# Kernel tuning notes

Measured on AMD Instinct MI355X. Metric: run time of the kernel, lower is better.

The kernel has to match this reference:

```python
"""Two layers of a hybrid parallel-branch backbone for a diffusion / flow-matching generator.

Inputs:
  x      (BATCH, SEQ, D_MODEL)      noisy latent tokens on a flattened grid of width GRID_W
  c      (BATCH, D_MODEL)           per-sample conditioning vector (timestep + pooled condition)
  ctx    (BATCH, CTX_LEN, D_MODEL)  context tokens, an un-noised prefix sharing the trunk weights
  c_ctx  (D_MODEL,)                 learned constant modulation vector for context tokens
  per-layer parameters stacked on a leading DEPTH axis.
Output:
  (BATCH, SEQ, D_MODEL) latent stream after DEPTH layers.

Each layer: adaLN(RMSNorm(.)) -> ONE combined input projection whose columns are split among
  A: differential attention (4 heads, QK-norm, 2-D axial rotary on latent tokens)
  B: FNet-style 2-D Fourier mixing per channel group (+ per-group linear map)
  C: gMLP spatial gating unit over 128-token chunks (bidirectional, per head group)
each branch times SiLU(gate path), projected to D_MODEL, merged by per-channel sigmoid gates
computed from the input, then ONE output projection and an adaLN-gated residual.
"""
import math
import jax, jax.numpy as jnp
from jax import lax

D_MODEL = 1024
BATCH = 2
SEQ = 8192
DEPTH = 2

CTX_LEN = 256
GRID_W = 64

A_HEADS = 4
A_QK_DIM = 64
A_V_DIM = 2 * A_QK_DIM
A_WIDTH = A_HEADS * A_V_DIM
B_GROUPS = 4
B_GROUP_DIM = 64
B_WIDTH = B_GROUPS * B_GROUP_DIM
C_GROUPS = 4
C_GROUP_DIM = 64
C_WIDTH = C_GROUPS * C_GROUP_DIM
CHUNK = 128

N_BRANCH = 3
Q_BLOCK = 128
ROPE_BASE = 10000.0
AXIS_DIM = A_QK_DIM // 2
EPS = 1e-6

OFF_Q = 0
OFF_K = OFF_Q + A_WIDTH
OFF_V = OFF_K + A_WIDTH
OFF_F = OFF_V + A_WIDTH
OFF_U = OFF_F + B_WIDTH
OFF_VC = OFF_U + C_WIDTH
OFF_GATE = OFF_VC + C_WIDTH
GATE_WIDTH = A_WIDTH + B_WIDTH + C_WIDTH
OFF_MERGE = OFF_GATE + GATE_WIDTH
IN_WIDTH = OFF_MERGE + N_BRANCH * D_MODEL


def rms_norm(x, g):
    xf = x.astype(jnp.float32)
    y = xf * lax.rsqrt(jnp.mean(xf * xf, axis=-1, keepdims=True) + EPS)
    return (y * g.astype(jnp.float32)).astype(x.dtype)


def axial_rope_tables(n_tok):
    n_rows = n_tok // GRID_W
    row = jnp.repeat(jnp.arange(n_rows), GRID_W).astype(jnp.float32)
    col = jnp.tile(jnp.arange(GRID_W), n_rows).astype(jnp.float32)
    freqs = ROPE_BASE ** (-jnp.arange(0, AXIS_DIM, 2, dtype=jnp.float32) / AXIS_DIM)
    ang_r = row[:, None] * freqs
    ang_c = col[:, None] * freqs
    ang = jnp.concatenate([ang_r, ang_r, ang_c, ang_c], axis=-1)
    return jnp.cos(ang), jnp.sin(ang)


def rotate_half_axial(x):
    xs = x.reshape(x.shape[:-1] + (2, 2, AXIS_DIM // 2))
    x1, x2 = xs[..., 0, :], xs[..., 1, :]
    return jnp.stack([-x2, x1], axis=-2).reshape(x.shape)


def apply_rope(t, cos, sin):
    cos = cos[None, :, None, None, :].astype(t.dtype)
    sin = sin[None, :, None, None, :].astype(t.dtype)
    return t * cos + rotate_half_axial(t) * sin


def diff_attend(q, k, v, lam):
    s = jnp.einsum('bqhcd,bkhcd->bhcqk', q, k).astype(jnp.float32) * (A_QK_DIM ** -0.5)
    a = jax.nn.softmax(s, axis=-1)
    w = a[:, :, 0] - lam * a[:, :, 1]
    return jnp.einsum('bhqk,bkhe->bqhe', w.astype(v.dtype), v)


def blocked_latent_attention(q, k, v, lam):
    b, n = q.shape[:2]
    qb = q.reshape(b, n // Q_BLOCK, Q_BLOCK, A_HEADS, 2, A_QK_DIM).swapaxes(0, 1)
    ob = lax.map(lambda blk: diff_attend(blk, k, v, lam), qb)
    return ob.swapaxes(0, 1).reshape(b, n, A_HEADS, A_V_DIM)


def fourier_mix(f, w_f, b_f):
    b, n, _ = f.shape
    fg = f.reshape(b, n, B_GROUPS, B_GROUP_DIM).astype(jnp.float32)
    fr = jnp.fft.fft2(fg, axes=(1, 3), norm="ortho").real.astype(f.dtype)
    y = jnp.einsum('bngc,gcd->bngd', fr, w_f) + b_f
    return y.reshape(b, n, B_WIDTH)


def chunk_sgu(u, vc, ln_g, ln_b, w_s, b_s):
    b, n, _ = vc.shape
    vf = vc.astype(jnp.float32)
    mu = jnp.mean(vf, axis=-1, keepdims=True)
    var = jnp.mean(jnp.square(vf - mu), axis=-1, keepdims=True)
    vn = ((vf - mu) * lax.rsqrt(var + EPS) * ln_g.astype(jnp.float32)
          + ln_b.astype(jnp.float32)).astype(vc.dtype)
    vn = vn.reshape(b, n // CHUNK, CHUNK, C_GROUPS, C_GROUP_DIM)
    s = jnp.einsum('gpq,bnqgc->bnpgc', w_s, vn) + b_s.T[:, :, None]
    return u * s.reshape(b, n, C_WIDTH)


def merge_branches(p, o_a, w_f, b_f, ln_g, ln_b, w_s, b_s, w_br_a, w_br_b, w_br_c, w_out):
    o_b = fourier_mix(p[..., OFF_F:OFF_U], w_f, b_f)
    o_c = chunk_sgu(p[..., OFF_U:OFF_VC], p[..., OFF_VC:OFF_GATE], ln_g, ln_b, w_s, b_s)
    gate = jax.nn.silu(p[..., OFF_GATE:OFF_MERGE])
    ya = (o_a * gate[..., :A_WIDTH]) @ w_br_a
    yb = (o_b * gate[..., A_WIDTH:A_WIDTH + B_WIDTH]) @ w_br_b
    yc = (o_c * gate[..., A_WIDTH + B_WIDTH:]) @ w_br_c
    m = jax.nn.sigmoid(p[..., OFF_MERGE:])
    y = (m[..., :D_MODEL] * ya + m[..., D_MODEL:2 * D_MODEL] * yb
         + m[..., 2 * D_MODEL:] * yc)
    return y @ w_out


def setup_inputs(seed: int = 0) -> dict:
    key = jax.random.key(seed)
    ks = jax.random.split(key, 28)
    L, D = DEPTH, D_MODEL

    def nrm(k, shape, scale):
        return jax.random.normal(k, shape, jnp.float32) * scale

    return {
        "x": nrm(ks[0], (BATCH, SEQ, D), 1.0),
        "c": nrm(ks[1], (BATCH, D), 1.0),
        "ctx": nrm(ks[2], (BATCH, CTX_LEN, D), 1.0),
        "c_ctx": nrm(ks[3], (D,), 1.0),
        "w_ada": nrm(ks[4], (L, D, 3 * D), 0.5 * D ** -0.5),
        "b_ada": nrm(ks[5], (L, 3 * D), 0.02),
        "g_norm": 1.0 + nrm(ks[6], (L, D), 0.02),
        "w_in": nrm(ks[7], (L, D, IN_WIDTH), D ** -0.5),
        "g_q": 1.0 + nrm(ks[8], (L, A_QK_DIM), 0.02),
        "g_k": 1.0 + nrm(ks[9], (L, A_QK_DIM), 0.02),
        "lam_q1": nrm(ks[10], (L, A_QK_DIM), 0.1),
        "lam_k1": nrm(ks[11], (L, A_QK_DIM), 0.1),
        "lam_q2": nrm(ks[12], (L, A_QK_DIM), 0.1),
        "lam_k2": nrm(ks[13], (L, A_QK_DIM), 0.1),
        "g_sub": 1.0 + nrm(ks[14], (L, A_V_DIM), 0.02),
        "w_f": nrm(ks[15], (L, B_GROUPS, B_GROUP_DIM, B_GROUP_DIM), B_GROUP_DIM ** -0.5),
        "b_f": nrm(ks[16], (L, B_GROUPS, B_GROUP_DIM), 0.02),
        "ln_g": 1.0 + nrm(ks[17], (L, C_WIDTH), 0.02),
        "ln_b": nrm(ks[18], (L, C_WIDTH), 0.02),
        "w_s": nrm(ks[19], (L, C_GROUPS, CHUNK, CHUNK), CHUNK ** -0.5),
        "b_s": 1.0 + nrm(ks[20], (L, C_GROUPS, CHUNK), 0.02),
        "w_br_a": nrm(ks[21], (L, A_WIDTH, D), A_WIDTH ** -0.5),
        "w_br_b": nrm(ks[22], (L, B_WIDTH, D), B_WIDTH ** -0.5),
        "w_br_c": nrm(ks[23], (L, C_WIDTH, D), C_WIDTH ** -0.5),
        "w_out": nrm(ks[24], (L, D, D), D ** -0.5),
    }


def reference(x, c, ctx, c_ctx, w_ada, b_ada, g_norm, w_in, g_q, g_k,
              lam_q1, lam_k1, lam_q2, lam_k2, g_sub, w_f, b_f, ln_g, ln_b,
              w_s, b_s, w_br_a, w_br_b, w_br_c, w_out):
    b, n, _ = x.shape
    n_ctx = ctx.shape[1]
    cos, sin = axial_rope_tables(n)
    for l in range(DEPTH):
        last = l == DEPTH - 1
        lam_init = 0.8 - 0.6 * math.exp(-0.3 * l)
        lam = (jnp.exp(jnp.sum(lam_q1[l].astype(jnp.float32) * lam_k1[l].astype(jnp.float32)))
               - jnp.exp(jnp.sum(lam_q2[l].astype(jnp.float32) * lam_k2[l].astype(jnp.float32)))
               + lam_init)

        shift, scale, gate = jnp.split(jax.nn.silu(c) @ w_ada[l] + b_ada[l], 3, axis=-1)
        shift_c, scale_c, gate_c = jnp.split(jax.nn.silu(c_ctx) @ w_ada[l] + b_ada[l], 3, axis=-1)
        h = rms_norm(x, g_norm[l]) * (1.0 + scale[:, None, :]) + shift[:, None, :]
        h_ctx = rms_norm(ctx, g_norm[l]) * (1.0 + scale_c) + shift_c

        if last:
            kv_ctx = h_ctx @ w_in[l][:, OFF_K:OFF_F]
        else:
            p_ctx = h_ctx @ w_in[l]
            kv_ctx = p_ctx[..., OFF_K:OFF_F]
        k_ctx = rms_norm(kv_ctx[..., :A_WIDTH].reshape(b, n_ctx, A_HEADS, 2, A_QK_DIM), g_k[l])
        v_ctx = kv_ctx[..., A_WIDTH:].reshape(b, n_ctx, A_HEADS, A_V_DIM)

        p = h @ w_in[l]
        q = apply_rope(rms_norm(p[..., OFF_Q:OFF_K].reshape(b, n, A_HEADS, 2, A_QK_DIM), g_q[l]), cos, sin)
        k = apply_rope(rms_norm(p[..., OFF_K:OFF_V].reshape(b, n, A_HEADS, 2, A_QK_DIM), g_k[l]), cos, sin)
        v = p[..., OFF_V:OFF_F].reshape(b, n, A_HEADS, A_V_DIM)
        k_all = jnp.concatenate([k, k_ctx], axis=1)
        v_all = jnp.concatenate([v, v_ctx], axis=1)
        o_a = blocked_latent_attention(q, k_all, v_all, lam)
        o_a = (rms_norm(o_a, g_sub[l]) * (1.0 - lam_init)).reshape(b, n, A_WIDTH)
        out = merge_branches(p, o_a, w_f[l], b_f[l], ln_g[l], ln_b[l], w_s[l], b_s[l],
                             w_br_a[l], w_br_b[l], w_br_c[l], w_out[l])

        if not last:
            q_c = rms_norm(p_ctx[..., OFF_Q:OFF_K].reshape(b, n_ctx, A_HEADS, 2, A_QK_DIM), g_q[l])
            o_ac = diff_attend(q_c, k_ctx, v_ctx, lam)
            o_ac = (rms_norm(o_ac, g_sub[l]) * (1.0 - lam_init)).reshape(b, n_ctx, A_WIDTH)
            out_c = merge_branches(p_ctx, o_ac, w_f[l], b_f[l], ln_g[l], ln_b[l], w_s[l], b_s[l],
                                   w_br_a[l], w_br_b[l], w_br_c[l], w_out[l])
            ctx = ctx + gate_c * out_c

        x = x + gate[:, None, :] * out
    return x
```

## Files before the change

kernel.hip:

```cpp
#include <hip/hip_runtime.h>
#include <cstdio>
#include <cstdint>

#ifndef MK_N_LAUNCHES
#define MK_N_LAUNCHES 1
#endif

#define LAS __attribute__((address_space(3)))
#define GAS __attribute__((address_space(1)))
typedef unsigned short bf16_t;
typedef short bf16x8 __attribute__((ext_vector_type(8)));
typedef short s16x4 __attribute__((ext_vector_type(4)));
typedef float f32x4 __attribute__((ext_vector_type(4)));
typedef float f32x2 __attribute__((ext_vector_type(2)));
typedef float f32x16 __attribute__((ext_vector_type(16)));
typedef unsigned u32x4 __attribute__((ext_vector_type(4)));
typedef unsigned u32x2 __attribute__((ext_vector_type(2)));

constexpr int DM = 1024, BATCH = 2, SEQ = 8192, NCTX = 256, DEPTH = 2;
constexpr int MLAT = BATCH * SEQ, MCTX = BATCH * NCTX, MT = MLAT + MCTX;
constexpr int NKEY = SEQ + NCTX, NKT = NKEY / 64;
constexpr int INW = 6400;
constexpr int OFF_Q = 0, OFF_K = 512, OFF_V = 1024, OFF_F = 1536, OFF_U = 1792, OFF_VC = 2048, OFF_GATE = 2304, OFF_MERGE = 3328;
constexpr int NPHYS = 6656;
constexpr float EPS = 1e-6f;
constexpr float QSCALE = 0.125f * 1.4426950408889634f;

constexpr size_t KiB = 1024, MiB = 1u << 20;
constexpr size_t WS_CTL = 0, CTL_ZERO_BYTES = 64 * KiB;
constexpr size_t WS_MODP = 1 * MiB;
constexpr size_t WS_MODF = WS_MODP + 2304 * KiB;
constexpr size_t WS_ROPE = WS_MODF + 72 * KiB;
constexpr size_t WS_TW = WS_ROPE + 16 * KiB;
constexpr size_t WS_LAM = WS_TW + 64 * KiB;
constexpr size_t WS_C128 = WS_LAM + 1 * KiB;
constexpr size_t WS_S128 = WS_C128 + 32 * KiB;
constexpr size_t WS_T64 = WS_S128 + 32 * KiB;
constexpr size_t WS_TC256 = WS_T64 + 16 * KiB;
constexpr size_t WS_WSIMG = WS_TC256 + 256 * KiB;
constexpr size_t WS_SMALL_END = WS_WSIMG + 256 * KiB;
static_assert(WS_SMALL_END <= 5 * MiB, "small tables");
constexpr size_t WS_WIN = 5 * MiB;
constexpr size_t WS_WBR = 31 * MiB;
constexpr size_t WS_WOUT = 35 * MiB;
constexpr size_t WS_CTX1 = 39 * MiB;
constexpr size_t WS_H = 41 * MiB;
constexpr size_t WS_A = 74 * MiB;
constexpr size_t WS_R = 107 * MiB;
constexpr size_t SZ_QG = (size_t)MT * 512 * 2, SZ_KIMG = (size_t)BATCH * 4 * NKT * 16384, SZ_Z2 = (size_t)MT * 512 * 2, SZ_UG = (size_t)MT * 256 * 2, SZ_GS = (size_t)MT * 768 * 2;
constexpr size_t WS_QG = WS_R, WS_KIMG = WS_QG + SZ_QG, WS_VIMG = WS_KIMG + SZ_KIMG, WS_Z2 = WS_VIMG + SZ_KIMG, WS_UG = WS_Z2 + SZ_Z2, WS_VC = WS_UG + SZ_UG, WS_GS = WS_VC + SZ_UG;
constexpr size_t WS_MS = WS_R;
constexpr size_t WS_END = WS_GS + SZ_GS;
constexpr size_t WS_MSC = 224 * MiB;
static_assert(WS_R + (size_t)MT * 3072 * 2 <= 256 * MiB && WS_END <= WS_MSC && WS_MSC + (size_t)MCTX * 3072 * 2 <= 256 * MiB, "d_ws map");

__device__ __forceinline__ unsigned f2bf(float f) { unsigned u = __builtin_bit_cast(unsigned, f); return (u + 0x7fffu + ((u >> 16) & 1u)) >> 16; }
__device__ __forceinline__ unsigned pk2(float lo, float hi) { return f2bf(lo) | (f2bf(hi) << 16); }
__device__ __forceinline__ unsigned cvt_pk_bf16(float lo, float hi) { unsigned r; asm volatile("v_cvt_pk_bf16_f32 %0, %1, %2" : "=v"(r) : "v"(lo), "v"(hi)); return r; }
__device__ __forceinline__ float bf2f(unsigned short v) { return __builtin_bit_cast(float, (unsigned)v << 16); }
__device__ __forceinline__ float bflo(unsigned w) { return __builtin_bit_cast(float, w << 16); }
__device__ __forceinline__ float bfhi(unsigned w) { return __builtin_bit_cast(float, w & 0xffff0000u); }
__device__ __forceinline__ float fast_sigmoid(float x) { return __builtin_amdgcn_rcpf(1.0f + __builtin_amdgcn_exp2f(-1.4426950408889634f * x)); }
__device__ __forceinline__ float fast_silu(float x) { return x * fast_sigmoid(x); }
__device__ __forceinline__ int crow(int r, int hi) { return (r & 3) + 8 * (r >> 2) + 4 * hi; }
__host__ __device__ __forceinline__ int perm32(int rho) { const int n = rho >> 4, i = rho & 15; return 8 * (i >> 2) + 4 * n + (i & 3); }
__host__ __device__ __forceinline__ int invperm32(int c) { return 16 * ((c >> 2) & 1) + 4 * (c >> 3) + (c & 3); }
#define LDS_WAIT() asm volatile("s_waitcnt lgkmcnt(0)" ::: "memory")
#define VM_WAIT() asm volatile("s_waitcnt vmcnt(0)" ::: "memory")

namespace pg8 {
constexpr int BM = 256, BK = 64, HALF = 128, HTB = HALF * BK * 2  , STAGE_BYTES = 8 * HTB;
__host__ __device__ __forceinline__ int lds_byte(int r, int c) { const int st = (r >> 4) * 2 + (c >> 5), rr = r & 15, cc = c & 31, ob = rr * 64 + cc * 2; return st * 1024 + (ob ^ (((ob >> 9) & 1) << 5)); }
__host__ __device__ __forceinline__ void stage_rc(int b, int& R, int& C) { const int st = b / 1024, sb = b % 1024, swz = sb ^ (((sb >> 9) & 1) << 5); R = (st >> 1) * 16 + swz / 64; C = (st & 1) * 32 + (swz % 64) / 2; }

struct Unit { int pm, pn, seg; };
struct Gemm { const bf16_t* A; const bf16_t* Bt; int lda, ldb; int k0_0, k0_1, k0_2; int nt_0, nt_1, nt_2; };

template <class Epi, class Sched, bool ALIGN_EPI = false, bool SP2 = false>
__device__ __forceinline__ void gemm_phase(LAS unsigned char* lds, const Gemm g, const Sched& S, const Epi& E, const int tid) {
    const int wid = __builtin_amdgcn_readfirstlane(tid >> 6), lane = tid & 63, wr = wid >> 2, wc = wid & 3, fr = lane & 15, fq = lane >> 4;
    unsigned voffA[2], voffB[2];
#pragma unroll
    for (int i = 0; i < 2; ++i) { int R, C; stage_rc(tid * 16 + i * 8192, R, C); voffA[i] = (unsigned)(R * g.lda + C) * 2u; voffB[i] = (unsigned)(R * g.ldb + C) * 2u; }
    const size_t kstep = (size_t)(BK * 2);
    const size_t hstepA = (size_t)HALF * g.lda * 2, hstepB = (size_t)HALF * g.ldb * 2;
    const size_t tstepA = 2 * hstepA, tstepB = 2 * hstepB;
    const unsigned ldsw = (unsigned)wid * 1024u;
    const int aoff = lds_byte(wr * 64 + fr, fq * 8), boff = lds_byte(wc * 32 + fr, fq * 8);
#define PG8_SA(b, h) (((b) * 2 + (h)) * HTB)
#define PG8_SB(b, h) ((4 + (b) * 2 + (h)) * HTB)
#define PG8_STAGE(bufoff, gbase, voff) do { _Pragma("unroll") for (int _i = 0; _i < 2; ++_i) \
        __builtin_amdgcn_global_load_lds((const unsigned*)((const char*)(gbase) + (voff)[_i]), (LAS unsigned*)(lds + (bufoff) + ldsw + _i * 8192), 16, 0, 0); } while (0)
#define PG8_LDA(dst, b, h) do { _Pragma("unroll") for (int m = 0; m < 4; ++m) _Pragma("unroll") for (int k = 0; k < 2; ++k) dst[m][k] = *(const LAS bf16x8*)(lds + PG8_SA(b, h) + aoff + m * 2048 + k * 1024); } while (0)
#define PG8_LDB(dst, b, h) do { _Pragma("unroll") for (int n = 0; n < 2; ++n) _Pragma("unroll") for (int k = 0; k < 2; ++k) dst[n][k] = *(const LAS bf16x8*)(lds + PG8_SB(b, h) + boff + n * 2048 + k * 1024); } while (0)
#define PG8_MMA(ai, bj, At, Bt) do { __builtin_amdgcn_s_setprio(1); _Pragma("unroll") for (int m = 0; m < 4; ++m) _Pragma("unroll") for (int n = 0; n < 2; ++n) _Pragma("unroll") for (int k = 0; k < 2; ++k) \
        acc[ai][bj][m][n] = __builtin_amdgcn_mfma_f32_16x16x32_bf16(Bt[n][k], At[m][k], acc[ai][bj][m][n], 0, 0, 0); __builtin_amdgcn_s_setprio(0); } while (0)
#define PG8_WAIT_V(n) asm volatile("s_waitcnt vmcnt(" #n ")" ::: "memory")
#define PG8_WAIT_L(n) asm volatile("s_waitcnt lgkmcnt(" #n ")" ::: "memory")
#define PG8_BAR __builtin_amdgcn_s_barrier()
#define PG8_SCHED __builtin_amdgcn_sched_barrier(0)
#define PG8_K0(u) ((u).seg == 0 ? g.k0_0 : ((u).seg == 1 ? g.k0_1 : g.k0_2))
#define PG8_NT(u) ((u).seg == 0 ? g.nt_0 : ((u).seg == 1 ? g.nt_1 : g.nt_2))
#define PG8_UA(u) ((const char*)g.A + (size_t)(u).pm * tstepA + (size_t)PG8_K0(u) * 2)
#define PG8_UB(u) ((const char*)g.Bt + (size_t)(u).pn * tstepB + (size_t)PG8_K0(u) * 2)
    Unit cur, nxt; int ui = 0;
    if (!S.next(0, cur)) return;
    f32x4 acc[2][2][4][2];
#pragma unroll
    for (int a = 0; a < 2; ++a)
#pragma unroll
        for (int b = 0; b < 2; ++b)
#pragma unroll
            for (int m = 0; m < 4; ++m)
#pragma unroll
                for (int n = 0; n < 2; ++n) acc[a][b][m][n] = (f32x4){0.f, 0.f, 0.f, 0.f};
    bf16x8 At[4][2], B0[2][2], B1[2][2];
    const char* cA = PG8_UA(cur); const char* cB = PG8_UB(cur); int nt = PG8_NT(cur);
    if constexpr (SP2) {
        PG8_STAGE(PG8_SB(0, 0), cB, voffB); PG8_STAGE(PG8_SB(0, 1), cB + hstepB, voffB); PG8_STAGE(PG8_SA(0, 0), cA, voffA); PG8_STAGE(PG8_SA(0, 1), cA + hstepA, voffA);
        if (wr == 1) PG8_BAR;
        PG8_WAIT_V(2); PG8_BAR;
        PG8_STAGE(PG8_SB(1, 0), cB + kstep, voffB); PG8_STAGE(PG8_SA(1, 0), cA + kstep, voffA); PG8_STAGE(PG8_SB(1, 1), cB + hstepB + kstep, voffB);
        PG8_WAIT_V(6); PG8_BAR;
    } else {
        PG8_STAGE(PG8_SB(0, 0), cB, voffB); PG8_STAGE(PG8_SA(0, 0), cA, voffA); PG8_STAGE(PG8_SB(0, 1), cB + hstepB, voffB); PG8_STAGE(PG8_SA(0, 1), cA + hstepA, voffA);
        if (wr == 1) PG8_BAR;
        PG8_WAIT_V(4); PG8_BAR;
        PG8_STAGE(PG8_SB(1, 0), cB + kstep, voffB); PG8_STAGE(PG8_SA(1, 0), cA + kstep, voffA); PG8_STAGE(PG8_SB(1, 1), cB + hstepB + kstep, voffB);
        PG8_WAIT_V(6); PG8_BAR;
    }
    for (;;) {
        const bool has_next = S.next(ui + 1, nxt);
        const char* nA = has_next ? PG8_UA(nxt) : cA; const char* nB = has_next ? PG8_UB(nxt) : cB;
        for (int t = 0; t < nt; t += 2) {
            const bool last = (t == nt - 2);
            const char* a1 = cA + (size_t)(t + 1) * kstep;
            const char* a2 = last ? nA : cA + (size_t)(t + 2) * kstep; const char* b2 = last ? nB : cB + (size_t)(t + 2) * kstep;
            const char* a3 = a2 + kstep; const char* b3 = b2 + kstep;
            if constexpr (SP2) {
            PG8_LDB(B0, 0, 0); PG8_LDB(B1, 0, 1); PG8_SCHED; PG8_LDA(At, 0, 0); PG8_STAGE(PG8_SA(1, 1), a1 + hstepA, voffA);
            PG8_WAIT_V(8); PG8_WAIT_L(0); PG8_BAR; PG8_MMA(0, 0, At, B0); PG8_MMA(0, 1, At, B1); PG8_BAR; PG8_SCHED;
            PG8_LDA(At, 0, 1); PG8_STAGE(PG8_SB(0, 0), b2, voffB); PG8_STAGE(PG8_SB(0, 1), b2 + hstepB, voffB); PG8_STAGE(PG8_SA(0, 0), a2, voffA);
            PG8_WAIT_V(8); PG8_WAIT_L(0); PG8_BAR; PG8_MMA(1, 0, At, B0); PG8_MMA(1, 1, At, B1); PG8_BAR; PG8_SCHED;
            PG8_LDB(B0, 1, 0); PG8_LDB(B1, 1, 1); PG8_SCHED; PG8_LDA(At, 1, 0); PG8_STAGE(PG8_SA(0, 1), a2 + hstepA, voffA);
            PG8_WAIT_V(8); PG8_WAIT_L(0); PG8_BAR; PG8_MMA(0, 0, At, B0); PG8_MMA(0, 1, At, B1); PG8_BAR; PG8_SCHED;
            PG8_LDA(At, 1, 1); PG8_STAGE(PG8_SB(1, 0), b3, voffB); PG8_STAGE(PG8_SB(1, 1), b3 + hstepB, voffB); PG8_STAGE(PG8_SA(1, 0), a3, voffA);
            PG8_WAIT_V(8); PG8_WAIT_L(0); PG8_BAR; PG8_MMA(1, 0, At, B0); PG8_MMA(1, 1, At, B1); PG8_BAR; PG8_SCHED;
            } else {
            PG8_LDB(B0, 0, 0); PG8_SCHED; PG8_LDA(At, 0, 0); PG8_STAGE(PG8_SA(1, 1), a1 + hstepA, voffA);
            PG8_WAIT_L(8); PG8_BAR; PG8_WAIT_L(0); PG8_MMA(0, 0, At, B0); PG8_BAR; PG8_SCHED;
            PG8_LDB(B1, 0, 1); PG8_STAGE(PG8_SB(0, 0), b2, voffB);
            PG8_BAR; PG8_WAIT_L(0); PG8_MMA(0, 1, At, B1); PG8_BAR;
            PG8_LDA(At, 0, 1); PG8_STAGE(PG8_SA(0, 0), a2, voffA);
            PG8_BAR; PG8_WAIT_L(0); PG8_MMA(1, 0, At, B0); PG8_BAR; PG8_SCHED;
            PG8_STAGE(PG8_SB(0, 1), b2 + hstepB, voffB);
            PG8_WAIT_V(6); PG8_BAR; PG8_MMA(1, 1, At, B1); PG8_BAR;
            PG8_LDB(B0, 1, 0); PG8_SCHED; PG8_LDA(At, 1, 0); PG8_STAGE(PG8_SA(0, 1), a2 + hstepA, voffA);
            PG8_WAIT_L(8); PG8_BAR; PG8_WAIT_L(0); PG8_MMA(0, 0, At, B0); PG8_BAR; PG8_SCHED;
            PG8_LDB(B1, 1, 1); PG8_STAGE(PG8_SB(1, 0), b3, voffB);
            PG8_BAR; PG8_WAIT_L(0); PG8_MMA(0, 1, At, B1); PG8_BAR;
            PG8_LDA(At, 1, 1); PG8_STAGE(PG8_SA(1, 0), a3, voffA);
            PG8_BAR; PG8_WAIT_L(0); PG8_MMA(1, 0, At, B0); PG8_BAR; PG8_SCHED;
            PG8_STAGE(PG8_SB(1, 1), b3 + hstepB, voffB);
            PG8_WAIT_V(6); PG8_BAR; PG8_MMA(1, 1, At, B1); PG8_BAR;
            }
        }
        if constexpr (ALIGN_EPI) { if (wr == 0) PG8_BAR; }
        E(acc, cur, wr, wc, fr, fq);
        if (!has_next) break;
#pragma unroll
        for (int a = 0; a < 2; ++a)
#pragma unroll
            for (int b = 0; b < 2; ++b)
#pragma unroll
                for (int m = 0; m < 4; ++m)
#pragma unroll
                    for (int n = 0; n < 2; ++n) acc[a][b][m][n] = (f32x4){0.f, 0.f, 0.f, 0.f};
        cur = nxt; cA = nA; cB = nB; nt = PG8_NT(cur); ++ui;
        if constexpr (ALIGN_EPI) { if (wr == 1) PG8_BAR; }
    }
    PG8_WAIT_V(0);
    if constexpr (!ALIGN_EPI) { if (wr == 0) PG8_BAR; }
    PG8_BAR;
#undef PG8_SA
#undef PG8_SB
#undef PG8_STAGE
#undef PG8_LDA
#undef PG8_LDB
#undef PG8_MMA
#undef PG8_WAIT_V
#undef PG8_WAIT_L
#undef PG8_BAR
#undef PG8_SCHED
#undef PG8_K0
#undef PG8_NT
#undef PG8_UA
#undef PG8_UB
}
}

#define XB_TMO      128
#define XB_XCNT(j)  (256  + 64 * (j))
#define XB_XSUB(j)  (1280 + 64 * (j))
#define XB_XGEN(j)  (2304 + 64 * (j))
#define XB_TOP      3328
#define XB_TOPGEN   3392
#define XCD_BAR_WORDS 3456
#define XB_SPIN_CAP (1u << 18)
__device__ __forceinline__ unsigned xb_ld(unsigned* p)              { return __hip_atomic_load(p, __ATOMIC_RELAXED, __HIP_MEMORY_SCOPE_AGENT); }
__device__ __forceinline__ unsigned xb_add(unsigned* p, unsigned v) { return __hip_atomic_fetch_add(p, v, __ATOMIC_RELAXED, __HIP_MEMORY_SCOPE_AGENT); }
__device__ __forceinline__ unsigned xb_xcc_id() { return (unsigned)__builtin_amdgcn_s_getreg((3 << 11) | 20) & 0xFu; }
#define XB_SPIN(cond, bar) do { unsigned _sp = 0; while (cond) { __builtin_amdgcn_s_sleep(1); \
    if ((++_sp & 255u) == 0u) { if (xb_ld(&(bar)[XB_TMO])) break; if (_sp > XB_SPIN_CAP) { atomicAdd(&(bar)[XB_TMO], 1u); break; } } } } while (0)
struct XcdBarrier { unsigned* bar; unsigned x; volatile LAS unsigned* st; };
__device__ __forceinline__ XcdBarrier xcd_barrier_post(unsigned* bar, volatile LAS unsigned* st) {
    XcdBarrier b; b.bar = bar; b.x = xb_xcc_id(); b.st = st;
    if (threadIdx.x == 0) (void)xb_add(&bar[XB_XCNT(b.x)], 1u);
    return b;
}
__device__ __forceinline__ void xcd_barrier_complete(unsigned* bar, unsigned x, unsigned& nloc, unsigned& nx) {
    const unsigned G = gridDim.x * gridDim.y * gridDim.z;
    unsigned sum, cnt, mine, sp = 0u;
    for (;;) {
        sum = 0u; cnt = 0u; mine = 0u;
#pragma unroll
        for (unsigned j = 0; j < 16; ++j) { const unsigned c = xb_ld(&bar[XB_XCNT(j)]); sum += c; cnt += (c > 0u) ? 1u : 0u; mine = (j == x) ? c : mine; }
        if (sum == G) break;
        __builtin_amdgcn_s_sleep(1);
        if ((++sp & 255u) == 0u) { if (xb_ld(&bar[XB_TMO])) break; if (sp > XB_SPIN_CAP) { atomicAdd(&bar[XB_TMO], 1u); break; } }
    }
    nloc = mine > 0u ? mine : 1u; nx = cnt > 0u ? cnt : 1u;
}
__device__ __forceinline__ void xcd_barrier(const XcdBarrier& b) {
    asm volatile("s_waitcnt vmcnt(0)" ::: "memory");
    __syncthreads();
    if (threadIdx.x == 0) {
        unsigned* bar = b.bar;
        __builtin_amdgcn_s_waitcnt(0);
        unsigned nloc = b.st[0], nx = b.st[1];
        if (nloc == 0u) { xcd_barrier_complete(bar, b.x, nloc, nx); b.st[0] = nloc; b.st[1] = nx; }
        const unsigned old = xb_add(&bar[XB_XSUB(b.x)], 1u);
        const unsigned gen = old / nloc;
        if (old + 1u == (gen + 1u) * nloc) {
            __builtin_amdgcn_fence(__ATOMIC_RELEASE, "agent");
            asm volatile("s_waitcnt vmcnt(0)" ::: "memory");
            const unsigned og = xb_add(&bar[XB_TOP], 1u);
            const unsigned tg = og / nx;
            if (og + 1u == (tg + 1u) * nx) xb_add(&bar[XB_TOPGEN], 1u);
            else XB_SPIN(xb_ld(&bar[XB_TOPGEN]) == tg, bar);
            __builtin_amdgcn_fence(__ATOMIC_ACQUIRE, "agent");
            xb_add(&bar[XB_XGEN(b.x)], 1u);
            asm volatile("s_waitcnt vmcnt(0)" ::: "memory");
        } else {
            XB_SPIN(xb_ld(&bar[XB_XGEN(b.x)]) == gen, bar);
            __builtin_amdgcn_fence(__ATOMIC_ACQUIRE, "agent");
            asm volatile("s_waitcnt vmcnt(0)" ::: "memory");
        }
    }
    __syncthreads();
}

constexpr int NWAVES = 8, NTHREADS = 512, GRID = 256;
constexpr int LDS_BYTES = 147456;
constexpr int MISC_OFF = 131072 + 320;
constexpr int CW_BAR = 4096;

struct Args {
    const float* in[25];
    float* out; unsigned char* ws;
    int ph_lo, ph_hi;
};

struct Frame {
    LAS unsigned char* lds;
    int tid, lane, wave, vcu;
    const float* const* in;
    float* out; unsigned char* ws;
};
enum { I_X = 0, I_C, I_CTX, I_CCTX, I_WADA, I_BADA, I_GNORM, I_WIN, I_GQ, I_GK, I_LQ1, I_LK1, I_LQ2, I_LK2, I_GSUB, I_WF, I_BF, I_LNG, I_LNB, I_WS, I_BS, I_WBRA, I_WBRB, I_WBRC, I_WOUT };

__device__ __forceinline__ void transpose_item(const float* W, int ldw, int k0, int lcol0, bool perm, bf16_t* dst, int ldd, int prow0, int dcol0, LAS float* scr, int lane) {
#pragma unroll 8
    for (int i = 0; i < 32; ++i) { const int kk = 2 * i + (lane >> 5); scr[kk * 33 + (lane & 31)] = W[(size_t)(k0 + kk) * ldw + lcol0 + (lane & 31)]; }
    LDS_WAIT(); asm volatile("" ::: "memory");
    const int c = lane & 7;
#pragma unroll
    for (int j = 0; j < 4; ++j) { const int n = (lane >> 3) + 8 * j; const int jn = perm ? perm32(n) : n; const LAS float* s = scr + (8 * c) * 33 + jn;
        u32x4 o; o.x = pk2(s[0 * 33], s[1 * 33]); o.y = pk2(s[2 * 33], s[3 * 33]); o.z = pk2(s[4 * 33], s[5 * 33]); o.w = pk2(s[6 * 33], s[7 * 33]);
        *(GAS u32x4*)(dst + (size_t)(prow0 + n) * ldd + dcol0 + k0 + 8 * c) = o; }
    LDS_WAIT(); asm volatile("" ::: "memory");
}
__device__ __forceinline__ bool win_block_map(int pb, int& lcol, bool& perm) {
    const int tile = pb >> 3, w = pb & 7, bj = w >> 2, wc = w & 3;
    if (tile < 2) { lcol = OFF_Q + (4 * (tile & 1) + wc) * 64 + 32 * bj; perm = false; return true; }
    if (tile < 4) { lcol = OFF_K + (4 * (tile & 1) + wc) * 64 + 32 * bj; perm = false; return true; }
    perm = true;
    if (tile < 6) { lcol = OFF_V + 256 * (tile - 4) + 32 * w; return true; }
    if (tile < 8) return false;
    if (tile < 10) { lcol = (bj == 0 ? OFF_U : OFF_GATE + 768) + 128 * (tile - 8) + 32 * wc; return true; }
    if (tile == 10) { lcol = OFF_VC + 32 * w; return true; }
    if (tile < 14) { lcol = OFF_GATE + 256 * (tile - 11) + 32 * w; return true; }
    lcol = OFF_MERGE + 256 * (tile - 14) + 32 * w; return true;
}
__device__ __forceinline__ float cos2pi(int a, int n) { return cospif(2.0f * (float)a / (float)n); }
__device__ __forceinline__ float sin2pi(int a, int n) { return sinpif(2.0f * (float)a / (float)n); }

__device__ __forceinline__ void ph0_prologue(const Args& a, LAS unsigned char* lds, int tid, int lane, int wave, int vcu, int pmask) {
    unsigned char* ws = a.ws;
    const int gw = vcu * NWAVES + wave, NGW = GRID * NWAVES;
    const int gt = vcu * NTHREADS + tid, NGT = GRID * NTHREADS;
    if (pmask & 1) {
        LAS float* scr = (LAS float*)(lds + wave * 16384);
        constexpr int I_WIN_N = DEPTH * 208 * 16;
        constexpr int I_BR_N = DEPTH * 32 * 16;
        constexpr int I_OUT_N = DEPTH * 32 * 16;
        for (int it = gw; it < I_WIN_N + I_BR_N + I_OUT_N; it += NGW) {
            int r = it;
            if (r < I_WIN_N) {
                const int l = r / (208 * 16), q = r % (208 * 16), pb = q >> 4, kb = q & 15; int lcol; bool perm;
                if (!win_block_map(pb, lcol, perm)) continue;
                transpose_item(a.in[I_WIN] + (size_t)l * DM * INW, INW, 64 * kb, lcol, perm, (bf16_t*)(ws + WS_WIN) + (size_t)l * NPHYS * DM, DM, 32 * pb, 0, scr, lane);
                continue;
            }
            r -= I_WIN_N;
            if (r < I_BR_N) {
                const int l = r / 512, q = r % 512, pb = q >> 4, kb = q & 15;
                const float* W; int ksrc;
                if (kb < 8) { W = a.in[I_WBRA] + (size_t)l * 512 * DM; ksrc = 64 * kb; } else if (kb < 12) { W = a.in[I_WBRB] + (size_t)l * 256 * DM; ksrc = 64 * (kb - 8); } else { W = a.in[I_WBRC] + (size_t)l * 256 * DM; ksrc = 64 * (kb - 12); }
                transpose_item(W, DM, ksrc, 32 * pb, true, (bf16_t*)(ws + WS_WBR) + (size_t)l * DM * DM, DM, 32 * pb, 64 * kb - ksrc, scr, lane);
                continue;
            }
            r -= I_BR_N;
            { const int l = r / 512, q = r % 512, pb = q >> 4, kb = q & 15;
              transpose_item(a.in[I_WOUT] + (size_t)l * DM * DM, DM, 64 * kb, 32 * pb, false, (bf16_t*)(ws + WS_WOUT) + (size_t)l * DM * DM, DM, 32 * pb, 0, scr, lane); }
        }
    }
    __syncthreads();
    if (pmask & 2) {
        LAS float* Wb = (LAS float*)lds;
        LAS float* TR = Wb + 64 * 65;
        LAS float* Tt = TR + 64 * 128;
        LAS float* Wf = Tt + 64 * 132;
        for (int it = vcu; it < DEPTH * 4 * 16; it += GRID) {
            const int l = it / 64, g = (it >> 4) & 3, kb = it & 15;
            const float* win = a.in[I_WIN] + (size_t)l * DM * INW; const float* wf = a.in[I_WF] + (size_t)(l * 4 + g) * 64 * 64;
            for (int e = tid; e < 4096; e += NTHREADS) { const int r = e >> 6, c = e & 63; Wb[r * 65 + c] = win[(size_t)(64 * kb + r) * INW + OFF_F + 64 * g + c]; Wf[e] = wf[e]; }
            for (int e = tid; e < 64 * 128; e += NTHREADS) { const int c = e >> 7, ri = (e >> 6) & 1, cp = e & 63; const int ph = (c * cp) & 63; TR[e] = ri ? -sin2pi(ph, 64) : cos2pi(ph, 64); }
            __syncthreads();
            const int tk = tid >> 5, tn = tid & 31;
            { f32x4 acc[4];
#pragma unroll
              for (int i = 0; i < 4; ++i) acc[i] = (f32x4){0.f, 0.f, 0.f, 0.f};
#pragma unroll 4
              for (int c = 0; c < 64; ++c) { const f32x4 bv = *(const LAS f32x4*)(TR + c * 128 + 4 * tn);
#pragma unroll
                  for (int i = 0; i < 4; ++i) acc[i] += bv * Wb[(4 * tk + i) * 65 + c]; }
#pragma unroll
              for (int i = 0; i < 4; ++i) *(LAS f32x4*)(Tt + (4 * tk + i) * 132 + 4 * tn) = acc[i]; }
            __syncthreads();
            { const int ri = tn >> 4, td = tn & 15;
              f32x4 acc[4];
#pragma unroll
              for (int i = 0; i < 4; ++i) acc[i] = (f32x4){0.f, 0.f, 0.f, 0.f};
#pragma unroll 4
              for (int cp = 0; cp < 64; ++cp) { const f32x4 bv = *(const LAS f32x4*)(Wf + cp * 64 + 4 * td);
#pragma unroll
                  for (int i = 0; i < 4; ++i) acc[i] += bv * Tt[(4 * tk + i) * 132 + ri * 64 + cp]; }
              bf16_t* dst = (bf16_t*)(ws + WS_WIN) + (size_t)l * NPHYS * DM;
#pragma unroll
              for (int e = 0; e < 4; ++e) { const int ch = 64 * g + 4 * td + e, prow = 6 * 256 + ri * 256 + (ch & ~31) + invperm32(ch & 31);
                  u32x2 w; w.x = pk2(acc[0][e], acc[1][e]); w.y = pk2(acc[2][e], acc[3][e]);
                  *(u32x2*)(dst + (size_t)prow * DM + 64 * kb + 4 * tk) = w; } }
            __syncthreads();
        }
    }
    if (pmask & 4) {
        float* ropec = (float*)(ws + WS_ROPE); float* ropes = ropec + 2048;
        for (int e = gt; e < 2048; e += NGT) { const int pos = e >> 4, f = e & 15; const float freq = powf(10000.0f, -(float)(2 * f) / 32.0f); const float ang = (float)pos * freq; ropec[e] = cosf(ang); ropes[e] = sinf(ang); }
        f32x2* tw = (f32x2*)(ws + WS_TW);
        for (int e = gt; e < 8192; e += NGT) tw[e] = (f32x2){cos2pi(e, 8192), sin2pi(e, 8192)};
        bf16_t* c128 = (bf16_t*)(ws + WS_C128); bf16_t* s128 = (bf16_t*)(ws + WS_S128);
        for (int e = gt; e < 4 * 8 * 64 * 8; e += NGT) { const int j = e & 7, ln = (e >> 3) & 63, s = (e >> 9) & 7, mb = e >> 12; const int row = 32 * mb + (ln & 31), k = 16 * s + 8 * (j >> 2) + 4 * (ln >> 5) + (j & 3);
            const int ph = (row * k) & 127; c128[e] = (bf16_t)f2bf(cos2pi(ph, 128)); s128[e] = (bf16_t)f2bf(sin2pi(ph, 128)); }
        bf16_t* t64 = (bf16_t*)(ws + WS_T64);
        for (int e = gt; e < 2 * 8 * 64 * 8; e += NGT) { const int j = e & 7, ln = (e >> 3) & 63, s = (e >> 9) & 7, mb = e >> 12; const int row = 32 * mb + (ln & 31), k = 16 * s + 8 * (j >> 2) + 4 * (ln >> 5) + (j & 3);
            const int ri = k >> 6, c = k & 63, ph = (row * c) & 63; t64[e] = (bf16_t)f2bf(ri ? sin2pi(ph, 64) : cos2pi(ph, 64)); }
        bf16_t* tc256 = (bf16_t*)(ws + WS_TC256);
        for (int e = gt; e < 8 * 32 * 64 * 8; e += NGT) { const int j = e & 7, ln = (e >> 3) & 63, s = (e >> 9) & 31, mb = e >> 14; const int row = 32 * mb + (ln & 31), k = 16 * s + 8 * (j >> 2) + 4 * (ln >> 5) + (j & 3);
            const int ri = k >> 8, n = k & 255, ph = (row * n) & 255; tc256[e] = (bf16_t)f2bf(ri ? sin2pi(ph, 256) : cos2pi(ph, 256)); }
        bf16_t* wsimg = (bf16_t*)(ws + WS_WSIMG);
        for (int e = gt; e < DEPTH * 4 * 4 * 8 * 64 * 8; e += NGT) { const int j = e & 7, ln = (e >> 3) & 63, s = (e >> 9) & 7, mb = (e >> 12) & 3, lg = e >> 14; const int row = 32 * mb + (ln & 31), k = 16 * s + 8 * (j >> 2) + 4 * (ln >> 5) + (j & 3);
            wsimg[e] = (bf16_t)f2bf(a.in[I_WS][(size_t)lg * 128 * 128 + row * 128 + k]); }
        if (gt < DEPTH) { const int l = gt; float s1 = 0.f, s2 = 0.f;
            for (int i = 0; i < 64; ++i) { s1 += a.in[I_LQ1][l * 64 + i] * a.in[I_LK1][l * 64 + i]; s2 += a.in[I_LQ2][l * 64 + i] * a.in[I_LK2][l * 64 + i]; }
            const float lam_init = 0.8f - 0.6f * expf(-0.3f * (float)l);
            float* lam = (float*)(ws + WS_LAM); lam[2 * l] = expf(s1) - expf(s2) + lam_init; lam[2 * l + 1] = 1.0f - lam_init; }
    }
    if (pmask & 8) {
        float* part = (float*)(ws + WS_MODP);
        for (int it = gw; it < DEPTH * 12 * 32; it += NGW) {
            const int l = it / 384, q = it % 384, cc = q >> 5, kc = q & 31; const int col = 256 * cc + 4 * lane;
            const float* w = a.in[I_WADA] + (size_t)l * DM * 3072 + col;
            f32x4 s0 = {0.f, 0.f, 0.f, 0.f}, s1 = s0, s2 = s0;
#pragma unroll 8
            for (int kk = 0; kk < 32; ++kk) { const int k = 32 * kc + kk; const f32x4 wv = *(const f32x4*)(w + (size_t)k * 3072);
                const float a0 = fast_silu(a.in[I_C][k]), a1 = fast_silu(a.in[I_C][DM + k]), a2 = fast_silu(a.in[I_CCTX][k]);
                s0 += wv * a0; s1 += wv * a1; s2 += wv * a2; }
            float* p = part + ((size_t)(l * 32 + kc) * 3) * 3072 + col;
            *(f32x4*)(p) = s0; *(f32x4*)(p + 3072) = s1; *(f32x4*)(p + 2 * 3072) = s2;
        }
    }
}

__device__ __forceinline__ void prepass(const Args& a, int l, LAS unsigned char* lds, int tid, int lane, int wave, int vcu) {
    unsigned char* ws = a.ws;
    const float* part = (const float*)(ws + WS_MODP); float* modf = (float*)(ws + WS_MODF);
    if (l == 0) {
        if (tid < 72) { const int o = vcu * 72 + tid; const int ll = o / 9216, rj = o % 9216, r = rj / 3072, j = rj % 3072; float s = a.in[I_BADA][ll * 3072 + j];
#pragma unroll 4
            for (int kc = 0; kc < 32; ++kc) s += part[((size_t)(ll * 32 + kc) * 3 + r) * 3072 + j];
            modf[o] = s; }
    }
    const int row0 = vcu * 66, row1 = row0 + 66;
    LAS float* coef = (LAS float*)lds;
    for (int r = 0; r < 3; ++r) {
        const int lo = r == 0 ? 0 : (r == 1 ? SEQ : MLAT), hi = r == 0 ? SEQ : (r == 1 ? MLAT : MT);
        if (row1 <= lo || row0 >= hi) continue;
        for (int k = tid; k < DM; k += NTHREADS) {
            float sh, sc;
            if (l == 0) { sh = a.in[I_BADA][k]; sc = a.in[I_BADA][DM + k];
#pragma unroll 4
                for (int kc = 0; kc < 32; ++kc) { const float* p = part + ((size_t)(kc) * 3 + r) * 3072; sh += p[k]; sc += p[DM + k]; } }
            else { sh = modf[(size_t)(l * 3 + r) * 3072 + k]; sc = modf[(size_t)(l * 3 + r) * 3072 + DM + k]; }
            coef[(r * 2) * DM + k] = a.in[I_GNORM][l * DM + k] * (1.0f + sc); coef[(r * 2 + 1) * DM + k] = sh;
        }
    }
    __syncthreads();
    const float* xlat = l == 0 ? a.in[I_X] : a.out; const float* xctx = l == 0 ? a.in[I_CTX] : (const float*)(ws + WS_CTX1);
    bf16_t* H = (bf16_t*)(ws + WS_H);
    for (int m = row0 + wave; m < row1; m += NWAVES) {
        const int r = m < SEQ ? 0 : (m < MLAT ? 1 : 2);
        const float* xrow = m < MLAT ? xlat + (size_t)m * DM : xctx + (size_t)(m - MLAT) * DM;
        const GAS f32x4* xr = (const GAS f32x4*)xrow + lane;
        f32x4 v[4]; float s2 = 0.f;
#pragma unroll
        for (int j = 0; j < 4; ++j) { v[j] = xr[64 * j]; s2 += (v[j].x * v[j].x + v[j].y * v[j].y) + (v[j].z * v[j].z + v[j].w * v[j].w); }
#pragma unroll
        for (int o = 1; o < 64; o <<= 1) s2 += __shfl_xor(s2, o);
        const float rstd = rsqrtf(s2 * (1.0f / DM) + EPS);
        GAS u32x2* o8 = (GAS u32x2*)(H + (size_t)m * DM) + lane;
#pragma unroll
        for (int j = 0; j < 4; ++j) { const f32x4 ga = *(const LAS f32x4*)(coef + (r * 2) * DM + 256 * j + 4 * lane), sh = *(const LAS f32x4*)(coef + (r * 2 + 1) * DM + 256 * j + 4 * lane);
            const f32x4 h = v[j] * rstd * ga + sh; u32x2 w; w.x = pk2(h.x, h.y); w.y = pk2(h.z, h.w); o8[64 * j] = w; }
    }
    __syncthreads();
}

struct TileSched {
    int x, c, pn0, npn, nseg, nctx, cpn0, cnpn;
    __device__ __forceinline__ bool next(int i, pg8::Unit& u) const {
        const int ti = i / nseg; u.seg = i - ti * nseg;
        const int j = ti * 32 + c;
        if (j < 8 * npn) { u.pm = 8 * x + (j & 7); u.pn = pn0 + (j >> 3); return true; }
        const int id = (j - 8 * npn) * 8 + x;
        if (id < nctx) { u.pm = 64 + (id & 1); u.pn = cpn0 + (id >> 1); return true; }
        return false;
    }
};

struct EpiIn {
    unsigned char* ws; const float* gq; const float* gk; const float* ropec; const float* ropes;
    __device__ __forceinline__ void operator()(const f32x4 (&acc)[2][2][4][2], const pg8::Unit& u, int wr, int wc, int fr, int fq) const {
        const bool ctx = u.pm >= 64; const int b = ctx ? u.pm - 64 : (u.pm >> 5);
        const int rbase = u.pm * 256 + wr * 64 + fr;
        const int pn = u.pn;
        if (pn < 4) {
            const bool isK = pn >= 2; const int gi = 4 * (pn & 1) + wc, h = gi >> 1, comp = gi & 1;
            const float* gsrc = isK ? gk : gq;
            f32x4 gv[2][2];
#pragma unroll
            for (int bj = 0; bj < 2; ++bj)
#pragma unroll
                for (int n = 0; n < 2; ++n) gv[bj][n] = *(const f32x4*)(gsrc + 32 * bj + 16 * n + 4 * fq);
#pragma unroll
            for (int ai = 0; ai < 2; ++ai)
#pragma unroll
                for (int m = 0; m < 4; ++m) {
                    const int row = rbase + ai * 128 + m * 16;
                    f32x4 v[2][2]; float ss = 0.f;
#pragma unroll
                    for (int bj = 0; bj < 2; ++bj)
#pragma unroll
                        for (int n = 0; n < 2; ++n) { v[bj][n] = acc[ai][bj][m][n]; ss += (v[bj][n].x * v[bj][n].x + v[bj][n].y * v[bj][n].y) + (v[bj][n].z * v[bj][n].z + v[bj][n].w * v[bj][n].w); }
                    ss += __shfl_xor(ss, 16); ss += __shfl_xor(ss, 32);
                    const float rstd = rsqrtf(ss * (1.0f / 64.0f) + EPS);
#pragma unroll
                    for (int bj = 0; bj < 2; ++bj)
#pragma unroll
                        for (int n = 0; n < 2; ++n) v[bj][n] = v[bj][n] * rstd * gv[bj][n];
                    int kx;
                    if (!ctx) { const int ntok = row - b * SEQ; kx = ntok;
#pragma unroll
                        for (int bj = 0; bj < 2; ++bj) { const int pos = bj == 0 ? (ntok >> 6) : (ntok & 63);
                            const f32x4 c4 = *(const f32x4*)(ropec + pos * 16 + 4 * fq), s4 = *(const f32x4*)(ropes + pos * 16 + 4 * fq);
                            const f32x4 x1 = v[bj][0], x2 = v[bj][1]; v[bj][0] = x1 * c4 - x2 * s4; v[bj][1] = x2 * c4 + x1 * s4; } }
                    else kx = SEQ + (row - MLAT - b * NCTX);
#pragma unroll
                    for (int bj = 0; bj < 2; ++bj) {
                        f32x4 p0 = v[bj][0], p1 = v[bj][1];
                        if (!isK) { p0 = p0 * QSCALE; p1 = p1 * QSCALE; }
                        u32x4 w; w.x = cvt_pk_bf16(p0.x, p0.y); w.y = cvt_pk_bf16(p0.z, p0.w); w.z = cvt_pk_bf16(p1.x, p1.y); w.w = cvt_pk_bf16(p1.z, p1.w);
                        if (!isK) *(u32x4*)((bf16_t*)(ws + WS_QG) + ((size_t)row * 4 + h) * 128 + comp * 64 + (bj * 4 + fq) * 8) = w;
                        else *(u32x4*)(ws + WS_KIMG + ((size_t)((b * 4 + h) * NKT + (kx >> 6)) * 16 + comp * 8 + bj * 4 + fq) * 1024 + (kx & 63) * 16) = w;
                    }
                }
            return;
        }
#pragma unroll
        for (int ai = 0; ai < 2; ++ai)
#pragma unroll
            for (int m = 0; m < 4; ++m) {
                const int row = rbase + ai * 128 + m * 16;
                if (pn == 8 || pn == 9) {
                    f32x4 p0, p1;
#pragma unroll
                    for (int e = 0; e < 4; ++e) { p0[e] = acc[ai][0][m][0][e] * fast_silu(acc[ai][1][m][0][e]); p1[e] = acc[ai][0][m][1][e] * fast_silu(acc[ai][1][m][1][e]); }
                    u32x4 w; w.x = cvt_pk_bf16(p0.x, p0.y); w.y = cvt_pk_bf16(p0.z, p0.w); w.z = cvt_pk_bf16(p1.x, p1.y); w.w = cvt_pk_bf16(p1.z, p1.w);
                    *(u32x4*)((bf16_t*)(ws + WS_UG) + (size_t)row * 256 + 128 * (pn - 8) + 32 * wc + 8 * fq) = w;
                    continue;
                }
#pragma unroll
                for (int bj = 0; bj < 2; ++bj) {
                    f32x4 p0 = acc[ai][bj][m][0], p1 = acc[ai][bj][m][1];
                    const int lc = 128 * bj + 32 * wc + 8 * fq;
                    unsigned char* dst;
                    if (pn < 6) { const int kx = ctx ? SEQ + (row - MLAT - b * NCTX) : row - b * SEQ; const int h = 2 * (pn - 4) + bj;
                        dst = ws + WS_VIMG + ((size_t)((b * 4 + h) * NKT + (kx >> 6)) * 16 + wc * 4 + ((kx & 63) >> 4)) * 1024 + (kx & 15) * 64 + fq * 16; }
                    else if (pn < 8) dst = ws + WS_Z2 + ((size_t)row * 512 + 256 * (pn - 6) + lc) * 2;
                    else if (pn == 10) dst = ws + WS_VC + ((size_t)row * 256 + lc) * 2;
                    else if (pn < 14) {
#pragma unroll
                        for (int e = 0; e < 4; ++e) { p0[e] = fast_silu(p0[e]); p1[e] = fast_silu(p1[e]); }
                        dst = ws + WS_GS + ((size_t)row * 768 + 256 * (pn - 11) + lc) * 2; }
                    else {
#pragma unroll
                        for (int e = 0; e < 4; ++e) { p0[e] = fast_sigmoid(p0[e]); p1[e] = fast_sigmoid(p1[e]); }
                        dst = ctx ? ws + WS_MSC + ((size_t)(row - MLAT) * 3072 + 256 * (pn - 14) + lc) * 2 : ws + WS_MS + ((size_t)row * 3072 + 256 * (pn - 14) + lc) * 2; }
                    u32x4 w; w.x = cvt_pk_bf16(p0.x, p0.y); w.y = cvt_pk_bf16(p0.z, p0.w); w.z = cvt_pk_bf16(p1.x, p1.y); w.w = cvt_pk_bf16(p1.z, p1.w);
                    *(u32x4*)dst = w;
                }
            }
    }
};

struct EpiY {
    const bf16_t* MS; bf16_t* Y;
    __device__ __forceinline__ void operator()(const f32x4 (&acc)[2][2][4][2], const pg8::Unit& u, int wr, int wc, int fr, int fq) const {
        const int rbase = u.pm * 256 + wr * 64 + fr;
#pragma unroll
        for (int ai = 0; ai < 2; ++ai)
#pragma unroll
            for (int m = 0; m < 4; ++m) {
                const int row = rbase + ai * 128 + m * 16;
#pragma unroll
                for (int bj = 0; bj < 2; ++bj) {
                    const int col = 256 * u.pn + 128 * bj + 32 * wc + 8 * fq;
                    const u32x4 mg = *(const u32x4*)(MS + (size_t)row * 3072 + u.seg * 1024 + col);
                    f32x4 p0 = acc[ai][bj][m][0], p1 = acc[ai][bj][m][1];
                    p0.x *= bflo(mg.x); p0.y *= bfhi(mg.x); p0.z *= bflo(mg.y); p0.w *= bfhi(mg.y); p1.x *= bflo(mg.z); p1.y *= bfhi(mg.z); p1.z *= bflo(mg.w); p1.w *= bfhi(mg.w);
                    bf16_t* yp = Y + (size_t)row * DM + col;
                    if (u.seg != 0) { const u32x4 yo = *(const u32x4*)yp;
                        p0.x += bflo(yo.x); p0.y += bfhi(yo.x); p0.z += bflo(yo.y); p0.w += bfhi(yo.y); p1.x += bflo(yo.z); p1.y += bfhi(yo.z); p1.z += bflo(yo.w); p1.w += bfhi(yo.w); }
                    u32x4 w; w.x = cvt_pk_bf16(p0.x, p0.y); w.y = cvt_pk_bf16(p0.z, p0.w); w.z = cvt_pk_bf16(p1.x, p1.y); w.w = cvt_pk_bf16(p1.z, p1.w);
                    *(u32x4*)yp = w;
                }
            }
    }
};

struct EpiOut {
    const float* xlat; float* olat; const float* xctx; float* octx; const float* gate;
    __device__ __forceinline__ void operator()(const f32x4 (&acc)[2][2][4][2], const pg8::Unit& u, int wr, int wc, int fr, int fq) const {
        const bool ctx = u.pm >= 64; const int r = ctx ? 2 : (u.pm >> 5);
        const int rbase = u.pm * 256 + wr * 64 + fr;
        const float* src = ctx ? xctx - (size_t)MLAT * DM : xlat; float* dst = ctx ? octx - (size_t)MLAT * DM : olat;
#pragma unroll
        for (int bj = 0; bj < 2; ++bj)
#pragma unroll
            for (int n = 0; n < 2; ++n) {
                const int col = 256 * u.pn + 128 * bj + 32 * wc + 16 * n + 4 * fq;
                const f32x4 gv = *(const f32x4*)(gate + (size_t)r * 3072 + col);
#pragma unroll
                for (int ai = 0; ai < 2; ++ai)
#pragma unroll
                    for (int m = 0; m < 4; ++m) { const size_t off = (size_t)(rbase + ai * 128 + m * 16) * DM + col;
                        const f32x4 xo = *(const f32x4*)(src + off); *(f32x4*)(dst + off) = xo + gv * acc[ai][bj][m][n]; }
            }
    }
};


__device__ __forceinline__ f32x4 mini_block(const bf16_t* A, int lda, const bf16_t* Bt, int ldb, int m0, int n0, int k0, int nk, int fr, int fq, f32x4 acc) {
    const bf16_t* ap = A + (size_t)(m0 + fr) * lda + k0 + 8 * fq; const bf16_t* bp = Bt + (size_t)(n0 + fr) * ldb + k0 + 8 * fq;
#pragma unroll 8
    for (int s = 0; s < nk; s += 32) acc = __builtin_amdgcn_mfma_f32_16x16x32_bf16(*(const bf16x8*)(bp + s), *(const bf16x8*)(ap + s), acc, 0, 0, 0);
    return acc;
}
__device__ __forceinline__ int mini_lcol(int n0, int fq) { return (n0 & ~31) + 8 * fq + 4 * ((n0 >> 4) & 1); }
__device__ __forceinline__ void ctx_merge_gates(unsigned char* ws, const bf16_t* Wl, int gw, int lane) {
    const int fr = lane & 15, fq = lane >> 4; const bf16_t* H = (const bf16_t*)(ws + WS_H); bf16_t* MS = (bf16_t*)(ws + WS_MS);
    for (int blk = gw; blk < 32 * 192; blk += GRID * NWAVES) { const int m0 = MLAT + 16 * (blk & 31), n0 = 16 * (blk >> 5);
        const f32x4 acc = mini_block(H, DM, Wl + (size_t)(14 * 256) * DM, DM, m0, n0, 0, DM, fr, fq, (f32x4){0.f, 0.f, 0.f, 0.f});
        u32x2 w; w.x = cvt_pk_bf16(fast_sigmoid(acc[0]), fast_sigmoid(acc[1])); w.y = cvt_pk_bf16(fast_sigmoid(acc[2]), fast_sigmoid(acc[3]));
        *(u32x2*)(MS + (size_t)(m0 + fr) * 3072 + mini_lcol(n0, fq)) = w; }
}
__device__ __forceinline__ void ctx_branch_proj(unsigned char* ws, const bf16_t* Wbr, int gw, int lane) {
    const int fr = lane & 15, fq = lane >> 4; const bf16_t* A = (const bf16_t*)(ws + WS_A); const bf16_t* MS = (const bf16_t*)(ws + WS_MSC) - (size_t)MLAT * 3072; bf16_t* Y = (bf16_t*)(ws + WS_H);
    for (int blk = gw; blk < 32 * 64; blk += GRID * NWAVES) { const int m0 = MLAT + 16 * (blk & 31), n0 = 16 * (blk >> 5); const int lc = mini_lcol(n0, fq);
        f32x4 y = {0.f, 0.f, 0.f, 0.f};
#pragma unroll
        for (int seg = 0; seg < 3; ++seg) { const int k0 = seg == 0 ? 0 : (seg == 1 ? 512 : 768), nk = seg == 0 ? 512 : 256;
            const f32x4 acc = mini_block(A, DM, Wbr, DM, m0, n0, k0, nk, fr, fq, (f32x4){0.f, 0.f, 0.f, 0.f});
            const u32x2 mg = *(const u32x2*)(MS + (size_t)(m0 + fr) * 3072 + seg * 1024 + lc);
            y[0] += acc[0] * bflo(mg.x); y[1] += acc[1] * bfhi(mg.x); y[2] += acc[2] * bflo(mg.y); y[3] += acc[3] * bfhi(mg.y); }
        u32x2 w; w.x = cvt_pk_bf16(y[0], y[1]); w.y = cvt_pk_bf16(y[2], y[3]);
        *(u32x2*)(Y + (size_t)(m0 + fr) * DM + lc) = w; }
}
__device__ __forceinline__ void ctx_out_proj(unsigned char* ws, const bf16_t* Wout, const float* ctx_in, const float* gate_ctx, int gw, int lane) {
    const int fr = lane & 15, fq = lane >> 4; const bf16_t* Y = (const bf16_t*)(ws + WS_H); float* C1 = (float*)(ws + WS_CTX1);
    for (int blk = gw; blk < 32 * 64; blk += GRID * NWAVES) { const int m0 = MLAT + 16 * (blk & 31), n0 = 16 * (blk >> 5);
        const f32x4 acc = mini_block(Y, DM, Wout, DM, m0, n0, 0, DM, fr, fq, (f32x4){0.f, 0.f, 0.f, 0.f});
        const size_t off = (size_t)(m0 - MLAT + fr) * DM + n0 + 4 * fq;
        const f32x4 g = *(const f32x4*)(gate_ctx + n0 + 4 * fq), x = *(const f32x4*)(ctx_in + off);
        *(f32x4*)(C1 + off) = x + g * acc; }
}

typedef short v4i16_t __attribute__((ext_vector_type(4)));
__device__ __forceinline__ s16x4 vtr(LAS const unsigned char* p) { return __builtin_bit_cast(s16x4, __builtin_amdgcn_ds_read_tr16_b64_v4i16((LAS v4i16_t*)p)); }
__device__ __forceinline__ int tr_lane_off(int lane) { return ((lane >> 4) & 1) * 32 + (lane & 3) * 8 + (4 * (lane >> 5) + ((lane & 15) >> 2)) * 64; }
__device__ __forceinline__ bf16x8 bfrag(LAS const unsigned char* piece_plus_laneoff) {
    const s16x4 lo = vtr(piece_plus_laneoff), hi = vtr(piece_plus_laneoff + 512);
    return (bf16x8){lo[0], lo[1], lo[2], lo[3], hi[0], hi[1], hi[2], hi[3]};
}
template <class RP> __device__ __forceinline__ void stage_pieces(LAS unsigned char* dst, int nrows, int ncols, RP rp, int tid) {
    const int cpr = ncols >> 3, total = nrows * cpr, pcs = ncols >> 5;
    for (int c = tid; c < total; c += NTHREADS) { const int row = c / cpr, cc = c - row * cpr;
        const u32x4 v = *(const u32x4*)(rp(row) + cc * 8);
        *(LAS u32x4*)(dst + ((row >> 4) * pcs + (cc >> 2)) * 1024 + (row & 15) * 64 + (cc & 3) * 16) = v; }
}
#define MFMA32(a, b, c) __builtin_amdgcn_mfma_f32_32x32x16_bf16(a, b, c, 0, 0, 0)
__device__ __forceinline__ bf16x8 afrag_img(const bf16_t* img, int KS, int mb, int s, int lane) { return *(const bf16x8*)(img + ((size_t)(mb * KS + s) * 64 + lane) * 8); }

__device__ __forceinline__ void f1_unit(unsigned char* ws, LAS unsigned char* lds, int unit, int tid, int lane, int wave) {
    const int b = unit >> 7, c = (unit >> 1) & 63, chh = unit & 1;
    bf16_t* Z2 = (bf16_t*)(ws + WS_Z2);
    const bf16_t* base = Z2 + ((size_t)(b * SEQ + c)) * 512 + chh * 128;
    stage_pieces(lds, 128, 128, [&](int r) { return base + (size_t)r * 64 * 512; }, tid);
    stage_pieces(lds + 32768, 128, 128, [&](int r) { return base + (size_t)r * 64 * 512 + 256; }, tid);
    __syncthreads();
    const int mb = wave & 3, cbp = wave >> 2, hi = lane >> 5, r32 = lane & 31, lo = tr_lane_off(lane);
    const bf16_t* c128 = (const bf16_t*)(ws + WS_C128); const bf16_t* s128 = (const bf16_t*)(ws + WS_S128);
    f32x16 outr[2], t1[2], t2[2];
#pragma unroll
    for (int e = 0; e < 2; ++e) { outr[e] = f32x16{}; t1[e] = f32x16{}; t2[e] = f32x16{}; }
#pragma unroll 1
    for (int s = 0; s < 8; ++s) {
        const bf16x8 cf = afrag_img(c128, 8, mb, s, lane), sf = afrag_img(s128, 8, mb, s, lane);
#pragma unroll
        for (int e = 0; e < 2; ++e) {
            const bf16x8 xr = bfrag(lds + (s * 4 + 2 * cbp + e) * 1024 + lo), xi = bfrag(lds + 32768 + (s * 4 + 2 * cbp + e) * 1024 + lo);
            outr[e] = MFMA32(cf, xr, outr[e]); outr[e] = MFMA32(sf, xi, outr[e]); t1[e] = MFMA32(cf, xi, t1[e]); t2[e] = MFMA32(sf, xr, t2[e]);
        }
    }
    const f32x2* tw = (const f32x2*)(ws + WS_TW);
#pragma unroll
    for (int e = 0; e < 2; ++e)
#pragma unroll
        for (int r = 0; r < 16; ++r) {
            const int k1 = 32 * mb + crow(r, hi), ch = chh * 128 + 32 * (2 * cbp + e) + r32;
            const float yr = outr[e][r], yi = t1[e][r] - t2[e][r];
            const f32x2 t = tw[(c * k1) & 8191];
            bf16_t* o = Z2 + ((size_t)(b * SEQ + 64 * k1 + c)) * 512 + ch;
            o[0] = (bf16_t)f2bf(yr * t.x + yi * t.y); o[256] = (bf16_t)f2bf(yi * t.x - yr * t.y);
            if ((r & 3) == 3) __builtin_amdgcn_sched_barrier(0);
        }
    __syncthreads();
}

__device__ __forceinline__ void sgu_unit(const Args& a, int l, LAS unsigned char* lds, int cu, int tid, int lane, int wave) {
    unsigned char* ws = a.ws;
    const int row0 = cu < 128 ? cu * 128 : MLAT + (cu - 128) * 128;
    const bf16_t* VC = (const bf16_t*)(ws + WS_VC);
    {
        const int tok = tid >> 2, qt = tid & 3;
        const u32x4* src = (const u32x4*)(VC + (size_t)(row0 + tok) * 256 + qt * 64);
        u32x4 raw[8]; float s = 0.f;
#pragma unroll
        for (int i = 0; i < 8; ++i) { raw[i] = src[i]; s += (bflo(raw[i].x) + bfhi(raw[i].x)) + (bflo(raw[i].y) + bfhi(raw[i].y)) + (bflo(raw[i].z) + bfhi(raw[i].z)) + (bflo(raw[i].w) + bfhi(raw[i].w)); }
        s += __shfl_xor(s, 1); s += __shfl_xor(s, 2);
        const float mu = s * (1.0f / 256.0f); float q = 0.f;
#pragma unroll
        for (int i = 0; i < 8; ++i) {
#pragma unroll
            for (int e = 0; e < 4; ++e) { const float d0 = bflo(raw[i][e]) - mu, d1 = bfhi(raw[i][e]) - mu; q += d0 * d0 + d1 * d1; } }
        q += __shfl_xor(q, 1); q += __shfl_xor(q, 2);
        const float rstd = rsqrtf(q * (1.0f / 256.0f) + EPS);
        const float* lg = a.in[I_LNG] + l * 256 + qt * 64; const float* lb = a.in[I_LNB] + l * 256 + qt * 64;
#pragma unroll
        for (int i = 0; i < 8; ++i) { u32x4 w;
#pragma unroll
            for (int e = 0; e < 4; ++e) { const int ch = 8 * i + 2 * e; w[e] = pk2((bflo(raw[i][e]) - mu) * rstd * lg[ch] + lb[ch], (bfhi(raw[i][e]) - mu) * rstd * lg[ch + 1] + lb[ch + 1]); }
            const int cc = qt * 8 + i;
            *(LAS u32x4*)(lds + ((tok >> 4) * 8 + (cc >> 2)) * 1024 + (tok & 15) * 64 + (cc & 3) * 16) = w; __builtin_amdgcn_sched_barrier(0); }
    }
    __syncthreads();
    const int g = wave >> 1, ph = wave & 1, hi = lane >> 5, r32 = lane & 31, lo = tr_lane_off(lane);
    const bf16_t* img = (const bf16_t*)(ws + WS_WSIMG) + (size_t)(l * 4 + g) * 16384;
    f32x16 acc[2][2];
#pragma unroll
    for (int i = 0; i < 2; ++i) { acc[i][0] = f32x16{}; acc[i][1] = f32x16{}; }
#pragma unroll 1
    for (int s = 0; s < 8; ++s) {
        const bf16x8 a0 = afrag_img(img, 8, 2 * ph, s, lane), a1 = afrag_img(img, 8, 2 * ph + 1, s, lane);
        const bf16x8 b0 = bfrag(lds + (s * 8 + 2 * g) * 1024 + lo), b1 = bfrag(lds + (s * 8 + 2 * g + 1) * 1024 + lo);
        acc[0][0] = MFMA32(a0, b0, acc[0][0]); acc[0][1] = MFMA32(a0, b1, acc[0][1]); acc[1][0] = MFMA32(a1, b0, acc[1][0]); acc[1][1] = MFMA32(a1, b1, acc[1][1]);
    }
    const bf16_t* UG = (const bf16_t*)(ws + WS_UG); bf16_t* A = (bf16_t*)(ws + WS_A);
    const float* bs = a.in[I_BS] + (size_t)(l * 4 + g) * 128;
#pragma unroll
    for (int i = 0; i < 2; ++i)
#pragma unroll
        for (int e = 0; e < 2; ++e)
#pragma unroll
            for (int r = 0; r < 16; ++r) { const int p = 32 * (2 * ph + i) + crow(r, hi), ch = 64 * g + 32 * e + r32;
                const float sv = acc[i][e][r] + bs[p]; const float ug = bf2f(UG[(size_t)(row0 + p) * 256 + ch]);
                A[(size_t)(row0 + p) * DM + 768 + ch] = (bf16_t)f2bf(ug * sv); if ((r & 3) == 3) __builtin_amdgcn_sched_barrier(0); }
    __syncthreads();
}

__device__ __forceinline__ void ctxf_unit(const Args& a, int l, LAS unsigned char* lds, int unit, int tid, int lane, int wave) {
    unsigned char* ws = a.ws;
    const int b = unit >> 2, chq = unit & 3;
    const bf16_t* Z2 = (const bf16_t*)(ws + WS_Z2);
    stage_pieces(lds, 512, 64, [&](int k) { return Z2 + (size_t)(MLAT + b * NCTX + (k & 255)) * 512 + (k >> 8) * 256 + chq * 64; }, tid);
    __syncthreads();
    const int mb = wave, hi = lane >> 5, r32 = lane & 31, lo = tr_lane_off(lane);
    const bf16_t* img = (const bf16_t*)(ws + WS_TC256);
    f32x16 acc[2]; acc[0] = f32x16{}; acc[1] = f32x16{};
#pragma unroll 4
    for (int s = 0; s < 32; ++s) { const bf16x8 af = afrag_img(img, 32, mb, s, lane);
        acc[0] = MFMA32(af, bfrag(lds + (s * 2) * 1024 + lo), acc[0]); acc[1] = MFMA32(af, bfrag(lds + (s * 2 + 1) * 1024 + lo), acc[1]); }
    const bf16_t* GS = (const bf16_t*)(ws + WS_GS); bf16_t* A = (bf16_t*)(ws + WS_A);
#pragma unroll
    for (int e = 0; e < 2; ++e)
#pragma unroll
        for (int r = 0; r < 16; ++r) { const int np = 32 * mb + crow(r, hi), ch = 64 * chq + 32 * e + r32; const size_t row = MLAT + b * NCTX + np;
            const float v = acc[e][r] * (1.0f / 128.0f) + a.in[I_BF][l * 256 + ch];
            A[row * DM + 512 + ch] = (bf16_t)f2bf(v * bf2f(GS[row * 768 + 512 + ch])); if ((r & 3) == 3) __builtin_amdgcn_sched_barrier(0); }
    __syncthreads();
}

__device__ __forceinline__ void f2_unit(const Args& a, int l, LAS unsigned char* lds, int unit, int tid, int lane, int wave) {
    unsigned char* ws = a.ws;
    const int b = unit >> 7, k1 = unit & 127;
    const bf16_t* Z2 = (const bf16_t*)(ws + WS_Z2);
    stage_pieces(lds, 128, 256, [&](int k) { return Z2 + (size_t)(b * SEQ + 64 * k1 + (k & 63)) * 512 + (k >> 6) * 256; }, tid);
    __syncthreads();
    const int cb = wave, hi = lane >> 5, r32 = lane & 31, lo = tr_lane_off(lane);
    const bf16_t* img = (const bf16_t*)(ws + WS_T64);
    f32x16 acc[2]; acc[0] = f32x16{}; acc[1] = f32x16{};
#pragma unroll 4
    for (int s = 0; s < 8; ++s) { const bf16x8 bf = bfrag(lds + (s * 8 + cb) * 1024 + lo);
        acc[0] = MFMA32(afrag_img(img, 8, 0, s, lane), bf, acc[0]); acc[1] = MFMA32(afrag_img(img, 8, 1, s, lane), bf, acc[1]); }
    const bf16_t* GS = (const bf16_t*)(ws + WS_GS); bf16_t* A = (bf16_t*)(ws + WS_A);
    const float nrm = 0.0013810679320049757f;
#pragma unroll
    for (int mb = 0; mb < 2; ++mb)
#pragma unroll
        for (int r = 0; r < 16; ++r) { const int k2 = 32 * mb + crow(r, hi), ch = 32 * cb + r32; const size_t row = (size_t)b * SEQ + k1 + 128 * k2;
            const float v = acc[mb][r] * nrm + a.in[I_BF][l * 256 + ch];
            A[row * DM + 512 + ch] = (bf16_t)f2bf(v * bf2f(GS[row * 768 + 512 + ch])); if ((r & 3) == 3) __builtin_amdgcn_sched_barrier(0); }
    __syncthreads();
}

__device__ __forceinline__ void glds16(const void* gsrc, unsigned lds_dst) { unsigned keep;
    asm volatile("s_mov_b32 %0, m0\n\ts_mov_b32 m0, %2\n\ts_nop 0\n\tglobal_load_lds_dwordx4 %1, off\n\ts_mov_b32 m0, %0" : "=&s"(keep) : "v"(gsrc), "s"(lds_dst) : "memory"); }
__device__ __forceinline__ void attn_unit(const Args& a, int l, LAS unsigned char* lds, int b, int h, int qrow0, int t0, int nt, int tid, int lane, int wave, bool dry) {
    unsigned char* ws = a.ws;
    const int comp = wave >> 2, qg = wave & 3, hi = lane >> 5, r32 = lane & 31;
    const bf16_t* Qg = (const bf16_t*)(ws + WS_QG);
    const unsigned char* kimg = ws + WS_KIMG + (size_t)(b * 4 + h) * NKT * 16384;
    const unsigned char* vimg = ws + WS_VIMG + (size_t)(b * 4 + h) * NKT * 16384;
    bf16x8 qr[4];
    { const bf16_t* qp = Qg + ((size_t)(qrow0 + 32 * qg + r32) * 4 + h) * 128 + comp * 64 + 8 * hi;
#pragma unroll
      for (int d0 = 0; d0 < 4; ++d0) qr[d0] = *(const bf16x8*)(qp + 16 * d0); }
    asm volatile("" : "+v"(qr[0]), "+v"(qr[1]), "+v"(qr[2]), "+v"(qr[3]));
    f32x16 o[4];
#pragma unroll
    for (int d = 0; d < 4; ++d) o[d] = f32x16{};
    float lsum = 0.f;
    const int lo = tr_lane_off(lane);
    const unsigned lds0 = (unsigned)(uintptr_t)lds;
    constexpr int KSL = 16384, VBASE = 3 * KSL;
#define ATT_DMA_K(t, slotb) do { const unsigned char* s_ = kimg + (size_t)(t) * 16384 + wave * 2048 + lane * 16; const unsigned d_ = (unsigned)__builtin_amdgcn_readfirstlane((int)(lds0 + (slotb) + wave * 2048)); \
        glds16(s_, d_); glds16(s_ + 1024, d_ + 1024); } while (0)
#define ATT_DMA_V(t, slotb) do { const unsigned char* s_ = vimg + (size_t)(t) * 16384 + wave * 2048 + lane * 16; const unsigned d_ = (unsigned)__builtin_amdgcn_readfirstlane((int)(lds0 + VBASE + (slotb) + wave * 2048)); \
        glds16(s_, d_); glds16(s_ + 1024, d_ + 1024); } while (0)
#define ATT_WAIT_BAR(N) asm volatile("s_waitcnt vmcnt(" #N ") lgkmcnt(0)\n\ts_barrier" ::: "memory")
#define SBAR() __builtin_amdgcn_sched_barrier(0)
#define PIN(x) asm volatile("" : "+v"(x))
    LAS const unsigned char* kp0 = lds + comp * 8192 + hi * 1024 + r32 * 16;
    LAS const unsigned char* vp0 = lds + VBASE + lo;
    bf16x8 kf[8];
#define KRD(j, slotb) do { kf[j] = *(const LAS bf16x8*)(kp0 + (slotb) + ((j) >> 1) * 2048 + ((j) & 1) * 512); } while (0)
    f32x16 pA0 = f32x16{}, pA1 = f32x16{}, pB0, pB1;
    u32x4 pw0, pw1, pw2, pw3;
    bf16x8 vA[8], vB[8];
    int sl_prev = 0, sl_cur = 0, sl_next = KSL;
#define ROT() do { sl_prev = sl_cur; sl_cur = sl_next; sl_next = (sl_next == 2 * KSL) ? 0 : sl_next + KSL; } while (0)
    ATT_DMA_K(t0, 0); ATT_DMA_V(t0, 0); ATT_DMA_K(t0 + 1, KSL); ATT_DMA_K(t0 + 2, 2 * KSL);
    ATT_WAIT_BAR(0);
#pragma unroll
    for (int j = 0; j < 8; ++j) KRD(j, 0);
    ATT_WAIT_BAR(0);
#define PKW(P, B) cvt_pk_bf16(P[B], P[B + 1])
#define EX(v) __builtin_amdgcn_exp2f(v)
#define GAPA(i, C, CIN, a0, a1, a2, a3, W0, W1, PWV) do { vA[i] = bfrag(vpp_ + (i) * 1024); SBAR(); \
        C = MFMA32(kf[i], qr[(i) >> 1], CIN); sacc += a0; sacc += a1; sacc += a2; sacc += a3; PIN(sacc); W0; W1; PIN(PWV); SBAR(); } while (0)
#define GAPB_V(j, d, PWV, X, B) do { o[d] = MFMA32(__builtin_bit_cast(bf16x8, PWV), vA[j], o[d]); X[B] = EX(X[B]); X[B + 1] = EX(X[B + 1]); PIN(X); vB[j] = bfrag(vpp_ + (8 + (j)) * 1024); SBAR(); } while (0)
#define GAPB_K(j, d, PWV, X, B) do { o[d] = MFMA32(__builtin_bit_cast(bf16x8, PWV), vB[(j) - 8], o[d]); X[B] = EX(X[B]); X[B + 1] = EX(X[B + 1]); PIN(X); KRD((j) - 8, sl_next); SBAR(); } while (0)
    const f32x16 zero16 = f32x16{};
#define STEP(C0, C1, P0, P1, t) do { SBAR(); \
        LAS const unsigned char* vpp_ = vp0 + sl_prev; float sacc = 0.f; \
        GAPA(0, C0, zero16, P0[0], P0[1], P0[2], P0[3],     pw0[0] = PKW(P0, 0),  pw0[1] = PKW(P0, 2),  pw0); \
        GAPA(1, C1, zero16, P0[4], P0[5], P0[6], P0[7],     pw0[2] = PKW(P0, 4),  pw0[3] = PKW(P0, 6),  pw0); \
        GAPA(2, C0, C0,     P0[8], P0[9], P0[10], P0[11],   pw1[0] = PKW(P0, 8),  pw1[1] = PKW(P0, 10), pw1); \
        GAPA(3, C1, C1,     P0[12], P0[13], P0[14], P0[15], pw1[2] = PKW(P0, 12), pw1[3] = PKW(P0, 14), pw1); \
        GAPA(4, C0, C0,     P1[0], P1[1], P1[2], P1[3],     pw2[0] = PKW(P1, 0),  pw2[1] = PKW(P1, 2),  pw2); \
        GAPA(5, C1, C1,     P1[4], P1[5], P1[6], P1[7],     pw2[2] = PKW(P1, 4),  pw2[3] = PKW(P1, 6),  pw2); \
        GAPA(6, C0, C0,     P1[8], P1[9], P1[10], P1[11],   pw3[0] = PKW(P1, 8),  pw3[1] = PKW(P1, 10), pw3); \
        GAPA(7, C1, C1,     P1[12], P1[13], P1[14], P1[15], pw3[2] = PKW(P1, 12), pw3[3] = PKW(P1, 14), pw3); \
        lsum += sacc; \
        if ((t) + 3 < nt) ATT_DMA_K(t0 + (t) + 3, sl_cur); \
        if ((t) + 1 < nt) ATT_DMA_V(t0 + (t) + 1, sl_next); \
        SBAR(); \
        GAPB_V(0, 0, pw0, C0, 0);  GAPB_V(1, 0, pw1, C0, 2);  GAPB_V(2, 0, pw2, C0, 4);  GAPB_V(3, 0, pw3, C0, 6); \
        GAPB_V(4, 1, pw0, C0, 8);  GAPB_V(5, 1, pw1, C0, 10); GAPB_V(6, 1, pw2, C0, 12); GAPB_V(7, 1, pw3, C0, 14); \
        GAPB_K(8, 2, pw0, C1, 0);  GAPB_K(9, 2, pw1, C1, 2);  GAPB_K(10, 2, pw2, C1, 4); GAPB_K(11, 2, pw3, C1, 6); \
        GAPB_K(12, 3, pw0, C1, 8); GAPB_K(13, 3, pw1, C1, 10); GAPB_K(14, 3, pw2, C1, 12); GAPB_K(15, 3, pw3, C1, 14); \
        if ((t) + 3 < nt) ATT_WAIT_BAR(4); else ATT_WAIT_BAR(0); \
        ROT(); } while (0)
#pragma unroll 1
    for (int t = 0; t < nt; t += 2) {
        STEP(pB0, pB1, pA0, pA1, t);
        STEP(pA0, pA1, pB0, pB1, t + 1);
    }
    {
        float sacc = 0.f;
#pragma unroll
        for (int r = 0; r < 16; ++r) sacc += pA0[r] + pA1[r];
        lsum += sacc;
        pw0 = (u32x4){PKW(pA0, 0), PKW(pA0, 2), PKW(pA0, 4), PKW(pA0, 6)}; pw1 = (u32x4){PKW(pA0, 8), PKW(pA0, 10), PKW(pA0, 12), PKW(pA0, 14)};
        pw2 = (u32x4){PKW(pA1, 0), PKW(pA1, 2), PKW(pA1, 4), PKW(pA1, 6)}; pw3 = (u32x4){PKW(pA1, 8), PKW(pA1, 10), PKW(pA1, 12), PKW(pA1, 14)};
        LAS const unsigned char* vpp_ = vp0 + sl_prev;
#pragma unroll
        for (int d = 0; d < 4; ++d) {
            const bf16x8 f0 = bfrag(vpp_ + (d * 4 + 0) * 1024), f1 = bfrag(vpp_ + (d * 4 + 1) * 1024), f2 = bfrag(vpp_ + (d * 4 + 2) * 1024), f3 = bfrag(vpp_ + (d * 4 + 3) * 1024);
            o[d] = MFMA32(__builtin_bit_cast(bf16x8, pw0), f0, o[d]); o[d] = MFMA32(__builtin_bit_cast(bf16x8, pw1), f1, o[d]);
            o[d] = MFMA32(__builtin_bit_cast(bf16x8, pw2), f2, o[d]); o[d] = MFMA32(__builtin_bit_cast(bf16x8, pw3), f3, o[d]);
        }
    }
    ATT_WAIT_BAR(0);
#undef ATT_DMA_K
#undef ATT_DMA_V
#undef ATT_WAIT_BAR
#undef SBAR
#undef PIN
#undef KRD
#undef ROT
#undef PKW
#undef EX
#undef GAPA
#undef GAPB_V
#undef GAPB_K
#undef STEP
    if (dry) return;
    LAS float* ost = (LAS float*)lds;
    LAS float* lw = (LAS float*)(lds + 72 * 1024);
    lsum += __shfl_xor(lsum, 32);
    if (hi == 0) lw[wave * 32 + r32] = lsum;
    LDS_WAIT(); asm volatile("" ::: "memory");
    const float* lamp = (const float*)(ws + WS_LAM) + 2 * l;
    const float lam = lamp[0], oscale = lamp[1];
    float rl[16];
#pragma unroll
    for (int r = 0; r < 16; ++r) rl[r] = __builtin_amdgcn_rcpf(lw[wave * 32 + crow(r, hi)]);
    if (comp == 0) {
#pragma unroll
        for (int d = 0; d < 4; ++d)
#pragma unroll
            for (int r = 0; r < 16; ++r) ost[(32 * qg + crow(r, hi)) * 132 + 32 * d + r32] = o[d][r] * rl[r];
    }
    __syncthreads();
    if (comp == 1) {
#pragma unroll
        for (int d = 0; d < 4; ++d)
#pragma unroll
            for (int r = 0; r < 16; ++r) ost[(32 * qg + crow(r, hi)) * 132 + 32 * d + r32] -= lam * o[d][r] * rl[r];
    }
    __syncthreads();
    {
        const int row = tid >> 2, qt = tid & 3; const LAS float* src = ost + row * 132 + 32 * qt;
        float v[32]; float ss = 0.f;
#pragma unroll
        for (int i = 0; i < 32; ++i) { v[i] = src[i]; ss += v[i] * v[i]; }
        ss += __shfl_xor(ss, 1); ss += __shfl_xor(ss, 2);
        const float rstd = rsqrtf(ss * (1.0f / 128.0f) + EPS) * oscale;
        const size_t grow = (size_t)qrow0 + row;
        const bf16_t* gs = (const bf16_t*)(ws + WS_GS) + grow * 768 + h * 128 + 32 * qt;
        bf16_t* dst = (bf16_t*)(ws + WS_A) + grow * DM + h * 128 + 32 * qt;
        const float* gsub = a.in[I_GSUB] + l * 128 + 32 * qt;
#pragma unroll
        for (int i = 0; i < 4; ++i) { const u32x4 gw = *(const u32x4*)(gs + 8 * i); u32x4 w;
#pragma unroll
            for (int e = 0; e < 4; ++e) { const int j = 8 * i + 2 * e; w[e] = pk2(v[j] * rstd * gsub[j] * bflo(gw[e]), v[j + 1] * rstd * gsub[j + 1] * bfhi(gw[e])); }
            *(u32x4*)(dst + 8 * i) = w; }
    }
    __syncthreads();
}

#ifndef REPEAT_PHASE
#define REPEAT_PHASE (-1)
#endif
constexpr int N_PHASES = 15 + (REPEAT_PHASE >= 0 ? 1 : 0);
__global__ void __launch_bounds__(NTHREADS, 2) fwd_kernel(Args args) {
    extern __shared__ __attribute__((aligned(16))) unsigned char lds_raw[];
    LAS unsigned char* lds = (LAS unsigned char*)lds_raw;
    const int tid = threadIdx.x, lane = tid & 63, wave = __builtin_amdgcn_readfirstlane(tid >> 6);
    const int bx = blockIdx.x, vcu = (bx % 8) * (GRID / 8) + bx / 8;
    unsigned char* ws = args.ws;
    volatile LAS unsigned* MISC = (volatile LAS unsigned*)(lds + MISC_OFF);
    for (int u = tid; u < 32; u += NTHREADS) MISC[u] = 0u;
    __syncthreads();
    XcdBarrier bar; bar.bar = (unsigned*)(ws + WS_CTL) + CW_BAR; bar.x = 0; bar.st = nullptr;
    const bool one_launch = (args.ph_hi - args.ph_lo) > 1;
    if (one_launch) bar = xcd_barrier_post((unsigned*)(ws + WS_CTL) + CW_BAR, MISC + 8);
#ifndef REPEAT_PHASE
#define REPEAT_PHASE (-1)
#endif
#ifndef PRO_PROBE
#define PRO_PROBE 15
#endif
#ifndef PHMASK
#define PHMASK 0xffff
#endif
#define EN(b) (((PHMASK) >> (b)) & 1)
#define LAUNDER() int tid_ = tid, vcu_ = vcu; asm volatile("" : "+v"(tid_)); asm volatile("" : "+s"(vcu_)); const int lane_ = tid_ & 63, wave_ = __builtin_amdgcn_readfirstlane(tid_ >> 6); (void)lane_; (void)wave_
#pragma unroll 1
    for (int pc = args.ph_lo; pc < args.ph_hi; ++pc) {
        const int ph = (REPEAT_PHASE >= 0 && pc > REPEAT_PHASE) ? pc - 1 : pc;
        const int l = ph >= 8 ? 1 : 0;
        const bool second = (REPEAT_PHASE >= 0 && pc == REPEAT_PHASE + 1); (void)second;
        const int kind = ph == 0 ? 6 : ((ph == 1 || ph == 8) ? 7 : (ph < 8 ? ph - 2 : ph - 9));
        const bf16_t* Wl = (const bf16_t*)(ws + WS_WIN) + (size_t)l * NPHYS * DM;
        LAUNDER();
        if (kind == 6) { if (EN(0)) ph0_prologue(args, lds, tid_, lane_, wave_, vcu_, second ? PRO_PROBE : 15); }
        else if (kind == 7) { if (EN(1)) prepass(args, ph == 1 ? 0 : 1, lds, tid_, lane_, wave_, vcu_); }
        else if (kind == 0) { if (EN(2)) {
            pg8::Gemm g{(const bf16_t*)(ws + WS_H), Wl, DM, DM, 0, 0, 0, 16, 16, 16};
            TileSched S{vcu_ >> 5, vcu_ & 31, 0, 14, 1, l == 0 ? 52 : 8, l == 0 ? 0 : 2, l == 0 ? 26 : 4};
            EpiIn E{ws, args.in[I_GQ] + l * 64, args.in[I_GK] + l * 64, (const float*)(ws + WS_ROPE), (const float*)(ws + WS_ROPE) + 2048};
            pg8::gemm_phase<EpiIn, TileSched, true, true>(lds, g, S, E, tid_); } }
        else if (kind == 1) { if (EN(3)) {
            if (EN(8)) f1_unit(ws, lds, vcu_, tid_, lane_, wave_);
            const int nsgu = l == 0 ? 132 : 128;
            if (EN(9)) for (int cu = vcu_; cu < nsgu; cu += GRID) sgu_unit(args, l, lds, cu, tid_, lane_, wave_);
            if (EN(10) && l == 0 && vcu_ >= 248) ctxf_unit(args, l, lds, vcu_ - 248, tid_, lane_, wave_); } }
        else if (kind == 2) { if (EN(4)) {
            if (EN(11) && !second) f2_unit(args, l, lds, vcu_, tid_, lane_, wave_);
            const int bh = vcu_ >> 5, qb = vcu_ & 31;
            if (EN(12)) {
                const int nun = (l == 0 && qb < 2) ? 3 : 2;
#pragma unroll 1
                for (int ui = 0; ui < nun; ++ui) {
                    const int qrow0 = ui < 2 ? (bh >> 2) * SEQ + 256 * qb + 128 * ui : MLAT + (bh >> 2) * NCTX + 128 * qb;
                    attn_unit(args, l, lds, bh >> 2, bh & 3, qrow0, ui < 2 ? 0 : SEQ / 64, ui < 2 ? NKT : NCTX / 64, tid_, lane_, wave_, second);
                }
            } } }
        else if (kind == 3) { if (EN(5)) {
            pg8::Gemm g{(const bf16_t*)(ws + WS_H), Wl, DM, DM, 0, 0, 0, 16, 16, 16};
            TileSched S{vcu_ >> 5, vcu_ & 31, 14, 12, 1, 0, 14, 12};
            EpiIn E{ws, nullptr, nullptr, nullptr, nullptr};
            pg8::gemm_phase<EpiIn, TileSched, true, true>(lds, g, S, E, tid_); } }
        else if (kind == 4) { if (EN(6)) {
            pg8::Gemm g{(const bf16_t*)(ws + WS_A), (const bf16_t*)(ws + WS_WBR) + (size_t)l * DM * DM, DM, DM, 0, 512, 768, 8, 4, 4};
            TileSched S{vcu_ >> 5, vcu_ & 31, 0, 4, 3, 0, 0, 4};
            if (l == 0) ctx_branch_proj(ws, (const bf16_t*)(ws + WS_WBR), vcu_ * NWAVES + wave_, lane_);
            EpiY E{(const bf16_t*)(ws + WS_MS), (bf16_t*)(ws + WS_H)};
            pg8::gemm_phase<EpiY, TileSched, true, true>(lds, g, S, E, tid_); } }
        else { if (EN(7)) {
            pg8::Gemm g{(const bf16_t*)(ws + WS_H), (const bf16_t*)(ws + WS_WOUT) + (size_t)l * DM * DM, DM, DM, 0, 0, 0, 16, 16, 16};
            TileSched S{vcu_ >> 5, vcu_ & 31, 0, 4, 1, 0, 0, 4};
            if (l == 0) ctx_out_proj(ws, (const bf16_t*)(ws + WS_WOUT), args.in[I_CTX], (const float*)(ws + WS_MODF) + 2 * 3072 + 2048, vcu_ * NWAVES + wave_, lane_);
            EpiOut E{l == 0 ? args.in[I_X] : args.out, args.out, args.in[I_CTX], (float*)(ws + WS_CTX1), (const float*)(ws + WS_MODF) + (size_t)(l * 3) * 3072 + 2048};
            pg8::gemm_phase<EpiOut, TileSched, true, true>(lds, g, S, E, tid_); } }
        if (pc + 1 < args.ph_hi) { XcdBarrier b2_ = bar; asm volatile("" : "+s"(b2_.bar)); xcd_barrier(b2_); }
    }
}

extern "C" void kernel_launch(void* const* d_in, const int* in_sizes, int n_in, void* d_out, int out_size, void* d_ws, size_t ws_size, hipStream_t stream) {
    static int ready = 0;
    if (ready == 0) {
        if (n_in != 25 || out_size != MLAT * DM || ws_size < 256 * MiB) { fprintf(stderr, "kernel_launch: unexpected shapes (n_in %d out %d ws %zu)\n", n_in, out_size, ws_size); ready = -1; return; }
        int dev = 0, cus = 0, per_cu = 0;
        hipGetDevice(&dev); hipDeviceGetAttribute(&cus, hipDeviceAttributeMultiprocessorCount, dev);
        if (hipFuncSetAttribute((const void*)fwd_kernel, hipFuncAttributeMaxDynamicSharedMemorySize, LDS_BYTES) != hipSuccess) { fprintf(stderr, "kernel_launch: hipFuncSetAttribute failed\n"); ready = -1; return; }
        hipOccupancyMaxActiveBlocksPerMultiprocessor(&per_cu, (const void*)fwd_kernel, NTHREADS, LDS_BYTES);
        (void)hipGetLastError();
        if (cus != GRID || per_cu < 1) fprintf(stderr, "kernel_launch: note: %d CUs, occupancy %d blocks/CU (built for 256 CUs, 1 block/CU)\n", cus, per_cu);
        ready = (cus >= GRID) ? 1 : -1;
    }
    if (ready < 0) return;
    hipMemsetAsync((char*)d_ws + WS_CTL, 0, CTL_ZERO_BYTES, stream);
    Args a{};
    for (int i = 0; i < 25; ++i) a.in[i] = (const float*)d_in[i];
    a.out = (float*)d_out; a.ws = (unsigned char*)d_ws;
#if MK_N_LAUNCHES == 1
    a.ph_lo = 0; a.ph_hi = N_PHASES;
    hipLaunchKernelGGL(fwd_kernel, dim3(GRID), dim3(NTHREADS), LDS_BYTES, stream, a);
#else
    for (int p = 0; p < N_PHASES; ++p) { a.ph_lo = p; a.ph_hi = p + 1; hipLaunchKernelGGL(fwd_kernel, dim3(GRID), dim3(NTHREADS), LDS_BYTES, stream, a); }
#endif
}
```

Baseline: 1.794 ms.

## Quantize merge gates to u8, accumulate branch projection in registers, merge phases

The merge-gate sigmoids are stored as 8-bit quantized values instead of bf16, which halves that write and read traffic. The three-segment branch-projection GEMM now keeps its accumulator across segments instead of writing and re-reading Y in bf16 each time. It rescales by stored ratios so a single store happens at the end. The Fourier/SGU work is moved into the attention phase and f2 into the gate GEMM phase, cutting the phase count from 15 to 13 and removing grid barriers. The u8 quantization and the ratio rescaling add precision error, and the new debug macros (DMA_TWICE, EXTRA_EXP, EXTRA_MFMA) default to off.

```diff
diff --git a/kernel.hip b/kernel.hip
--- a/kernel.hip
+++ b/kernel.hip
@@ -52,7 +52,7 @@
 constexpr size_t WS_MS = WS_R;
 constexpr size_t WS_END = WS_GS + SZ_GS;
 constexpr size_t WS_MSC = 224 * MiB;
-static_assert(WS_R + (size_t)MT * 3072 * 2 <= 256 * MiB && WS_END <= WS_MSC && WS_MSC + (size_t)MCTX * 3072 * 2 <= 256 * MiB, "d_ws map");
+static_assert(WS_MS + (size_t)MT * 3072 <= WS_Z2 && WS_END <= WS_MSC && WS_MSC + (size_t)MCTX * 3072 * 2 <= 256 * MiB, "d_ws map");
 
 __device__ __forceinline__ unsigned f2bf(float f) { unsigned u = __builtin_bit_cast(unsigned, f); return (u + 0x7fffu + ((u >> 16) & 1u)) >> 16; }
 __device__ __forceinline__ unsigned pk2(float lo, float hi) { return f2bf(lo) | (f2bf(hi) << 16); }
@@ -61,6 +61,9 @@
 __device__ __forceinline__ float bflo(unsigned w) { return __builtin_bit_cast(float, w << 16); }
 __device__ __forceinline__ float bfhi(unsigned w) { return __builtin_bit_cast(float, w & 0xffff0000u); }
 __device__ __forceinline__ float fast_sigmoid(float x) { return __builtin_amdgcn_rcpf(1.0f + __builtin_amdgcn_exp2f(-1.4426950408889634f * x)); }
+__device__ __forceinline__ unsigned ms_quant_pk(float x, unsigned sel, unsigned old) { const float q = __builtin_amdgcn_rcpf((1.0f / 255.0f) + __builtin_amdgcn_exp2f(__builtin_fmaf(x, -1.4426950408889634f, -7.994353436858858f)));
+    return __builtin_amdgcn_cvt_pk_u8_f32(__builtin_fmaxf(q, 1.0f), sel, old); }
+__device__ __forceinline__ float ub(unsigned w, int i) { return (float)((w >> (8 * i)) & 0xffu); }
 __device__ __forceinline__ float fast_silu(float x) { return x * fast_sigmoid(x); }
 __device__ __forceinline__ int crow(int r, int hi) { return (r & 3) + 8 * (r >> 2) + 4 * hi; }
 __host__ __device__ __forceinline__ int perm32(int rho) { const int n = rho >> 4, i = rho & 15; return 8 * (i >> 2) + 4 * n + (i & 3); }
@@ -166,8 +169,9 @@
             }
         }
         if constexpr (ALIGN_EPI) { if (wr == 0) PG8_BAR; }
-        E(acc, cur, wr, wc, fr, fq);
+        const bool reset_acc = E(acc, cur, wr, wc, fr, fq);
         if (!has_next) break;
+        if (reset_acc) {
 #pragma unroll
         for (int a = 0; a < 2; ++a)
 #pragma unroll
@@ -176,6 +180,7 @@
                 for (int m = 0; m < 4; ++m)
 #pragma unroll
                     for (int n = 0; n < 2; ++n) acc[a][b][m][n] = (f32x4){0.f, 0.f, 0.f, 0.f};
+        }
         cur = nxt; cA = nA; cB = nB; nt = PG8_NT(cur); ++ui;
         if constexpr (ALIGN_EPI) { if (wr == 1) PG8_BAR; }
     }
@@ -470,7 +475,7 @@
 
 struct EpiIn {
     unsigned char* ws; const float* gq; const float* gk; const float* ropec; const float* ropes;
-    __device__ __forceinline__ void operator()(const f32x4 (&acc)[2][2][4][2], const pg8::Unit& u, int wr, int wc, int fr, int fq) const {
+    __device__ __forceinline__ bool operator()(f32x4 (&acc)[2][2][4][2], const pg8::Unit& u, int wr, int wc, int fr, int fq) const {
         const bool ctx = u.pm >= 64; const int b = ctx ? u.pm - 64 : (u.pm >> 5);
         const int rbase = u.pm * 256 + wr * 64 + fr;
         const int pn = u.pn;
@@ -514,7 +519,7 @@
                         else *(u32x4*)(ws + WS_KIMG + ((size_t)((b * 4 + h) * NKT + (kx >> 6)) * 16 + comp * 8 + bj * 4 + fq) * 1024 + (kx & 63) * 16) = w;
                     }
                 }
-            return;
+            return true;
         }
 #pragma unroll
         for (int ai = 0; ai < 2; ++ai)
@@ -543,20 +548,23 @@
                         for (int e = 0; e < 4; ++e) { p0[e] = fast_silu(p0[e]); p1[e] = fast_silu(p1[e]); }
                         dst = ws + WS_GS + ((size_t)row * 768 + 256 * (pn - 11) + lc) * 2; }
                     else {
-#pragma unroll
-                        for (int e = 0; e < 4; ++e) { p0[e] = fast_sigmoid(p0[e]); p1[e] = fast_sigmoid(p1[e]); }
-                        dst = ctx ? ws + WS_MSC + ((size_t)(row - MLAT) * 3072 + 256 * (pn - 14) + lc) * 2 : ws + WS_MS + ((size_t)row * 3072 + 256 * (pn - 14) + lc) * 2; }
+                        unsigned q0 = 0u, q1 = 0u;
+#pragma unroll
+                        for (int e = 0; e < 4; ++e) { q0 = ms_quant_pk(p0[e], e, q0); q1 = ms_quant_pk(p1[e], e, q1); }
+                        unsigned char* d8 = ctx ? ws + WS_MSC + ((size_t)(row - MLAT) * 3072 + 256 * (pn - 14) + lc) : ws + WS_MS + ((size_t)row * 3072 + 256 * (pn - 14) + lc);
+                        u32x2 w8; w8.x = q0; w8.y = q1; *(u32x2*)d8 = w8; continue; }
                     u32x4 w; w.x = cvt_pk_bf16(p0.x, p0.y); w.y = cvt_pk_bf16(p0.z, p0.w); w.z = cvt_pk_bf16(p1.x, p1.y); w.w = cvt_pk_bf16(p1.z, p1.w);
                     *(u32x4*)dst = w;
                 }
             }
+        return true;
     }
 };
 
 struct EpiY {
-    const bf16_t* MS; bf16_t* Y;
-    __device__ __forceinline__ void operator()(const f32x4 (&acc)[2][2][4][2], const pg8::Unit& u, int wr, int wc, int fr, int fq) const {
-        const int rbase = u.pm * 256 + wr * 64 + fr;
+    const unsigned char* MS; bf16_t* Y;
+    __device__ __forceinline__ bool operator()(f32x4 (&acc)[2][2][4][2], const pg8::Unit& u, int wr, int wc, int fr, int fq) const {
+        const int rbase = u.pm * 256 + wr * 64 + fr; const int seg = u.seg;
 #pragma unroll
         for (int ai = 0; ai < 2; ++ai)
 #pragma unroll
@@ -565,22 +573,26 @@
 #pragma unroll
                 for (int bj = 0; bj < 2; ++bj) {
                     const int col = 256 * u.pn + 128 * bj + 32 * wc + 8 * fq;
-                    const u32x4 mg = *(const u32x4*)(MS + (size_t)row * 3072 + u.seg * 1024 + col);
-                    f32x4 p0 = acc[ai][bj][m][0], p1 = acc[ai][bj][m][1];
-                    p0.x *= bflo(mg.x); p0.y *= bfhi(mg.x); p0.z *= bflo(mg.y); p0.w *= bfhi(mg.y); p1.x *= bflo(mg.z); p1.y *= bfhi(mg.z); p1.z *= bflo(mg.w); p1.w *= bfhi(mg.w);
-                    bf16_t* yp = Y + (size_t)row * DM + col;
-                    if (u.seg != 0) { const u32x4 yo = *(const u32x4*)yp;
-                        p0.x += bflo(yo.x); p0.y += bfhi(yo.x); p0.z += bflo(yo.y); p0.w += bfhi(yo.y); p1.x += bflo(yo.z); p1.y += bfhi(yo.z); p1.z += bflo(yo.w); p1.w += bfhi(yo.w); }
-                    u32x4 w; w.x = cvt_pk_bf16(p0.x, p0.y); w.y = cvt_pk_bf16(p0.z, p0.w); w.z = cvt_pk_bf16(p1.x, p1.y); w.w = cvt_pk_bf16(p1.z, p1.w);
-                    *(u32x4*)yp = w;
+                    const unsigned char* mp = MS + (size_t)row * 3072 + seg * 1024 + col;
+                    const u32x2 mn = *(const u32x2*)mp;
+                    f32x4& p0 = acc[ai][bj][m][0]; f32x4& p1 = acc[ai][bj][m][1];
+                    if (seg < 2) { const u32x2 md = *(const u32x2*)(mp + 1024);
+#pragma unroll
+                        for (int e = 0; e < 4; ++e) { p0[e] *= ub(mn.x, e) * __builtin_amdgcn_rcpf(ub(md.x, e)); p1[e] *= ub(mn.y, e) * __builtin_amdgcn_rcpf(ub(md.y, e)); } }
+                    else {
+#pragma unroll
+                        for (int e = 0; e < 4; ++e) { p0[e] *= ub(mn.x, e) * (1.0f / 255.0f); p1[e] *= ub(mn.y, e) * (1.0f / 255.0f); }
+                        u32x4 w; w.x = cvt_pk_bf16(p0[0], p0[1]); w.y = cvt_pk_bf16(p0[2], p0[3]); w.z = cvt_pk_bf16(p1[0], p1[1]); w.w = cvt_pk_bf16(p1[2], p1[3]);
+                        *(u32x4*)(Y + (size_t)row * DM + col) = w; }
                 }
             }
+        return seg == 2;
     }
 };
 
 struct EpiOut {
     const float* xlat; float* olat; const float* xctx; float* octx; const float* gate;
-    __device__ __forceinline__ void operator()(const f32x4 (&acc)[2][2][4][2], const pg8::Unit& u, int wr, int wc, int fr, int fq) const {
+    __device__ __forceinline__ bool operator()(f32x4 (&acc)[2][2][4][2], const pg8::Unit& u, int wr, int wc, int fr, int fq) const {
         const bool ctx = u.pm >= 64; const int r = ctx ? 2 : (u.pm >> 5);
         const int rbase = u.pm * 256 + wr * 64 + fr;
         const float* src = ctx ? xctx - (size_t)MLAT * DM : xlat; float* dst = ctx ? octx - (size_t)MLAT * DM : olat;
@@ -596,6 +608,7 @@
                     for (int m = 0; m < 4; ++m) { const size_t off = (size_t)(rbase + ai * 128 + m * 16) * DM + col;
                         const f32x4 xo = *(const f32x4*)(src + off); *(f32x4*)(dst + off) = xo + gv * acc[ai][bj][m][n]; }
             }
+        return true;
     }
 };
 
@@ -615,14 +628,14 @@
         *(u32x2*)(MS + (size_t)(m0 + fr) * 3072 + mini_lcol(n0, fq)) = w; }
 }
 __device__ __forceinline__ void ctx_branch_proj(unsigned char* ws, const bf16_t* Wbr, int gw, int lane) {
-    const int fr = lane & 15, fq = lane >> 4; const bf16_t* A = (const bf16_t*)(ws + WS_A); const bf16_t* MS = (const bf16_t*)(ws + WS_MSC) - (size_t)MLAT * 3072; bf16_t* Y = (bf16_t*)(ws + WS_H);
+    const int fr = lane & 15, fq = lane >> 4; const bf16_t* A = (const bf16_t*)(ws + WS_A); const unsigned char* MS = (const unsigned char*)(ws + WS_MSC) - (size_t)MLAT * 3072; bf16_t* Y = (bf16_t*)(ws + WS_H);
     for (int blk = gw; blk < 32 * 64; blk += GRID * NWAVES) { const int m0 = MLAT + 16 * (blk & 31), n0 = 16 * (blk >> 5); const int lc = mini_lcol(n0, fq);
         f32x4 y = {0.f, 0.f, 0.f, 0.f};
 #pragma unroll
         for (int seg = 0; seg < 3; ++seg) { const int k0 = seg == 0 ? 0 : (seg == 1 ? 512 : 768), nk = seg == 0 ? 512 : 256;
             const f32x4 acc = mini_block(A, DM, Wbr, DM, m0, n0, k0, nk, fr, fq, (f32x4){0.f, 0.f, 0.f, 0.f});
-            const u32x2 mg = *(const u32x2*)(MS + (size_t)(m0 + fr) * 3072 + seg * 1024 + lc);
-            y[0] += acc[0] * bflo(mg.x); y[1] += acc[1] * bfhi(mg.x); y[2] += acc[2] * bflo(mg.y); y[3] += acc[3] * bfhi(mg.y); }
+            const unsigned mg = *(const unsigned*)(MS + (size_t)(m0 + fr) * 3072 + seg * 1024 + lc);
+            y[0] += acc[0] * ub(mg, 0) * (1.0f / 255.0f); y[1] += acc[1] * ub(mg, 1) * (1.0f / 255.0f); y[2] += acc[2] * ub(mg, 2) * (1.0f / 255.0f); y[3] += acc[3] * ub(mg, 3) * (1.0f / 255.0f); }
         u32x2 w; w.x = cvt_pk_bf16(y[0], y[1]); w.y = cvt_pk_bf16(y[2], y[3]);
         *(u32x2*)(Y + (size_t)(m0 + fr) * DM + lc) = w; }
 }
@@ -783,8 +796,19 @@
     __syncthreads();
 }
 
+#ifndef DMA_TWICE
+#define DMA_TWICE 0
+#endif
+#ifndef EXTRA_EXP
+#define EXTRA_EXP 0
+#endif
+#ifndef EXTRA_MFMA
+#define EXTRA_MFMA 0
+#endif
 __device__ __forceinline__ void glds16(const void* gsrc, unsigned lds_dst) { unsigned keep;
     asm volatile("s_mov_b32 %0, m0\n\ts_mov_b32 m0, %2\n\ts_nop 0\n\tglobal_load_lds_dwordx4 %1, off\n\ts_mov_b32 m0, %0" : "=&s"(keep) : "v"(gsrc), "s"(lds_dst) : "memory"); }
+__device__ __forceinline__ void glds16x2(const void* gsrc, unsigned lds_dst) { unsigned keep;
+    asm volatile("s_mov_b32 %0, m0\n\ts_mov_b32 m0, %2\n\ts_nop 0\n\tglobal_load_lds_dwordx4 %1, off\n\tglobal_load_lds_dwordx4 %1, off offset:1024\n\ts_mov_b32 m0, %0" : "=&s"(keep) : "v"(gsrc), "s"(lds_dst) : "memory"); }
 __device__ __forceinline__ void attn_unit(const Args& a, int l, LAS unsigned char* lds, int b, int h, int qrow0, int t0, int nt, int tid, int lane, int wave, bool dry) {
     unsigned char* ws = a.ws;
     const int comp = wave >> 2, qg = wave & 3, hi = lane >> 5, r32 = lane & 31;
@@ -804,9 +828,9 @@
     const unsigned lds0 = (unsigned)(uintptr_t)lds;
     constexpr int KSL = 16384, VBASE = 3 * KSL;
 #define ATT_DMA_K(t, slotb) do { const unsigned char* s_ = kimg + (size_t)(t) * 16384 + wave * 2048 + lane * 16; const unsigned d_ = (unsigned)__builtin_amdgcn_readfirstlane((int)(lds0 + (slotb) + wave * 2048)); \
-        glds16(s_, d_); glds16(s_ + 1024, d_ + 1024); } while (0)
+        glds16x2(s_, d_); if (DMA_TWICE) glds16x2(s_, d_); } while (0)
 #define ATT_DMA_V(t, slotb) do { const unsigned char* s_ = vimg + (size_t)(t) * 16384 + wave * 2048 + lane * 16; const unsigned d_ = (unsigned)__builtin_amdgcn_readfirstlane((int)(lds0 + VBASE + (slotb) + wave * 2048)); \
-        glds16(s_, d_); glds16(s_ + 1024, d_ + 1024); } while (0)
+        glds16x2(s_, d_); if (DMA_TWICE) glds16x2(s_, d_); } while (0)
 #define ATT_WAIT_BAR(N) asm volatile("s_waitcnt vmcnt(" #N ") lgkmcnt(0)\n\ts_barrier" ::: "memory")
 #define SBAR() __builtin_amdgcn_sched_barrier(0)
 #define PIN(x) asm volatile("" : "+v"(x))
@@ -827,10 +851,10 @@
 #define PKW(P, B) cvt_pk_bf16(P[B], P[B + 1])
 #define EX(v) __builtin_amdgcn_exp2f(v)
 #define GAPA(i, C, CIN, a0, a1, a2, a3, W0, W1, PWV) do { vA[i] = bfrag(vpp_ + (i) * 1024); SBAR(); \
-        C = MFMA32(kf[i], qr[(i) >> 1], CIN); sacc += a0; sacc += a1; sacc += a2; sacc += a3; PIN(sacc); W0; W1; PIN(PWV); SBAR(); } while (0)
-#define GAPB_V(j, d, PWV, X, B) do { o[d] = MFMA32(__builtin_bit_cast(bf16x8, PWV), vA[j], o[d]); X[B] = EX(X[B]); X[B + 1] = EX(X[B + 1]); PIN(X); vB[j] = bfrag(vpp_ + (8 + (j)) * 1024); SBAR(); } while (0)
-#define GAPB_K(j, d, PWV, X, B) do { o[d] = MFMA32(__builtin_bit_cast(bf16x8, PWV), vB[(j) - 8], o[d]); X[B] = EX(X[B]); X[B + 1] = EX(X[B + 1]); PIN(X); KRD((j) - 8, sl_next); SBAR(); } while (0)
-    const f32x16 zero16 = f32x16{};
+        C = MFMA32(kf[i], qr[(i) >> 1], CIN); if (EXTRA_MFMA) dacc = MFMA32(kf[i], qr[(i) >> 1], dacc); sacc += a0; sacc += a1; sacc += a2; sacc += a3; PIN(sacc); W0; W1; PIN(PWV); SBAR(); } while (0)
+#define GAPB_V(j, d, PWV, X, B) do { o[d] = MFMA32(__builtin_bit_cast(bf16x8, PWV), vA[j], o[d]); X[B] = EX(X[B]); X[B + 1] = EX(X[B + 1]); PIN(X); if (EXTRA_EXP) { dmy = EX(dmy); PIN(dmy); } vB[j] = bfrag(vpp_ + (8 + (j)) * 1024); SBAR(); } while (0)
+#define GAPB_K(j, d, PWV, X, B) do { o[d] = MFMA32(__builtin_bit_cast(bf16x8, PWV), vB[(j) - 8], o[d]); X[B] = EX(X[B]); X[B + 1] = EX(X[B + 1]); PIN(X); if (EXTRA_EXP) { dmy = EX(dmy); PIN(dmy); } KRD((j) - 8, sl_next); SBAR(); } while (0)
+    const f32x16 zero16 = f32x16{}; float dmy = 0.5f; (void)dmy; f32x16 dacc = f32x16{}; (void)dacc;
 #define STEP(C0, C1, P0, P1, t) do { SBAR(); \
         LAS const unsigned char* vpp_ = vp0 + sl_prev; float sacc = 0.f; \
         GAPA(0, C0, zero16, P0[0], P0[1], P0[2], P0[3],     pw0[0] = PKW(P0, 0),  pw0[1] = PKW(P0, 2),  pw0); \
@@ -849,7 +873,7 @@
         GAPB_V(4, 1, pw0, C0, 8);  GAPB_V(5, 1, pw1, C0, 10); GAPB_V(6, 1, pw2, C0, 12); GAPB_V(7, 1, pw3, C0, 14); \
         GAPB_K(8, 2, pw0, C1, 0);  GAPB_K(9, 2, pw1, C1, 2);  GAPB_K(10, 2, pw2, C1, 4); GAPB_K(11, 2, pw3, C1, 6); \
         GAPB_K(12, 3, pw0, C1, 8); GAPB_K(13, 3, pw1, C1, 10); GAPB_K(14, 3, pw2, C1, 12); GAPB_K(15, 3, pw3, C1, 14); \
-        if ((t) + 3 < nt) ATT_WAIT_BAR(4); else ATT_WAIT_BAR(0); \
+        if ((t) + 3 < nt) { if (DMA_TWICE) ATT_WAIT_BAR(8); else ATT_WAIT_BAR(4); } else ATT_WAIT_BAR(0); \
         ROT(); } while (0)
 #pragma unroll 1
     for (int t = 0; t < nt; t += 2) {
@@ -885,6 +909,7 @@
 #undef GAPB_V
 #undef GAPB_K
 #undef STEP
+    if (EXTRA_MFMA) asm volatile("" :: "v"(dacc));
     if (dry) return;
     LAS float* ost = (LAS float*)lds;
     LAS float* lw = (LAS float*)(lds + 72 * 1024);
@@ -933,7 +958,7 @@
 #ifndef REPEAT_PHASE
 #define REPEAT_PHASE (-1)
 #endif
-constexpr int N_PHASES = 15 + (REPEAT_PHASE >= 0 ? 1 : 0);
+constexpr int N_PHASES = 13 + (REPEAT_PHASE >= 0 ? 1 : 0);
 __global__ void __launch_bounds__(NTHREADS, 2) fwd_kernel(Args args) {
     extern __shared__ __attribute__((aligned(16))) unsigned char lds_raw[];
     LAS unsigned char* lds = (LAS unsigned char*)lds_raw;
@@ -960,9 +985,9 @@
 #pragma unroll 1
     for (int pc = args.ph_lo; pc < args.ph_hi; ++pc) {
         const int ph = (REPEAT_PHASE >= 0 && pc > REPEAT_PHASE) ? pc - 1 : pc;
-        const int l = ph >= 8 ? 1 : 0;
+        const int l = ph >= 7 ? 1 : 0;
         const bool second = (REPEAT_PHASE >= 0 && pc == REPEAT_PHASE + 1); (void)second;
-        const int kind = ph == 0 ? 6 : ((ph == 1 || ph == 8) ? 7 : (ph < 8 ? ph - 2 : ph - 9));
+        const int kind = ph == 0 ? 6 : ((ph == 1 || ph == 7) ? 7 : (ph < 7 ? ph - 2 : ph - 8));
         const bf16_t* Wl = (const bf16_t*)(ws + WS_WIN) + (size_t)l * NPHYS * DM;
         LAUNDER();
         if (kind == 6) { if (EN(0)) ph0_prologue(args, lds, tid_, lane_, wave_, vcu_, second ? PRO_PROBE : 15); }
@@ -972,13 +997,13 @@
             TileSched S{vcu_ >> 5, vcu_ & 31, 0, 14, 1, l == 0 ? 52 : 8, l == 0 ? 0 : 2, l == 0 ? 26 : 4};
             EpiIn E{ws, args.in[I_GQ] + l * 64, args.in[I_GK] + l * 64, (const float*)(ws + WS_ROPE), (const float*)(ws + WS_ROPE) + 2048};
             pg8::gemm_phase<EpiIn, TileSched, true, true>(lds, g, S, E, tid_); } }
-        else if (kind == 1) { if (EN(3)) {
-            if (EN(8)) f1_unit(ws, lds, vcu_, tid_, lane_, wave_);
-            const int nsgu = l == 0 ? 132 : 128;
-            if (EN(9)) for (int cu = vcu_; cu < nsgu; cu += GRID) sgu_unit(args, l, lds, cu, tid_, lane_, wave_);
-            if (EN(10) && l == 0 && vcu_ >= 248) ctxf_unit(args, l, lds, vcu_ - 248, tid_, lane_, wave_); } }
-        else if (kind == 2) { if (EN(4)) {
-            if (EN(11) && !second) f2_unit(args, l, lds, vcu_, tid_, lane_, wave_);
+        else if (kind == 1) { if (EN(4)) {
+            if (!second) {
+                if (EN(8)) f1_unit(ws, lds, vcu_, tid_, lane_, wave_);
+                const int nsgu = l == 0 ? 132 : 128;
+                if (EN(9)) for (int cu = 255 - vcu_; cu < nsgu; cu += GRID) sgu_unit(args, l, lds, cu, tid_, lane_, wave_);
+                if (EN(10) && l == 0 && vcu_ < 8) ctxf_unit(args, l, lds, vcu_, tid_, lane_, wave_);
+            }
             const int bh = vcu_ >> 5, qb = vcu_ & 31;
             if (EN(12)) {
                 const int nun = (l == 0 && qb < 2) ? 3 : 2;
@@ -988,16 +1013,17 @@
                     attn_unit(args, l, lds, bh >> 2, bh & 3, qrow0, ui < 2 ? 0 : SEQ / 64, ui < 2 ? NKT : NCTX / 64, tid_, lane_, wave_, second);
                 }
             } } }
-        else if (kind == 3) { if (EN(5)) {
+        else if (kind == 2) { if (EN(5)) {
+            if (EN(11)) f2_unit(args, l, lds, vcu_, tid_, lane_, wave_);
             pg8::Gemm g{(const bf16_t*)(ws + WS_H), Wl, DM, DM, 0, 0, 0, 16, 16, 16};
             TileSched S{vcu_ >> 5, vcu_ & 31, 14, 12, 1, 0, 14, 12};
             EpiIn E{ws, nullptr, nullptr, nullptr, nullptr};
             pg8::gemm_phase<EpiIn, TileSched, true, true>(lds, g, S, E, tid_); } }
-        else if (kind == 4) { if (EN(6)) {
+        else if (kind == 3) { if (EN(6)) {
             pg8::Gemm g{(const bf16_t*)(ws + WS_A), (const bf16_t*)(ws + WS_WBR) + (size_t)l * DM * DM, DM, DM, 0, 512, 768, 8, 4, 4};
             TileSched S{vcu_ >> 5, vcu_ & 31, 0, 4, 3, 0, 0, 4};
             if (l == 0) ctx_branch_proj(ws, (const bf16_t*)(ws + WS_WBR), vcu_ * NWAVES + wave_, lane_);
-            EpiY E{(const bf16_t*)(ws + WS_MS), (bf16_t*)(ws + WS_H)};
+            EpiY E{(const unsigned char*)(ws + WS_MS), (bf16_t*)(ws + WS_H)};
             pg8::gemm_phase<EpiY, TileSched, true, true>(lds, g, S, E, tid_); } }
         else { if (EN(7)) {
             pg8::Gemm g{(const bf16_t*)(ws + WS_H), (const bf16_t*)(ws + WS_WOUT) + (size_t)l * DM * DM, DM, DM, 0, 0, 0, 16, 16, 16};
```

New measurement: 1.743 ms. -2.8%, faster.
